# Optimization experiments

Measured on AMD Instinct MI355X. Metric: run time of the kernel, lower is better.

## Reference

```python
"""Hybrid bidirectional encoder trunk: DEPTH layers, each made of three sandwich-normalised sub-layers.

  1. parallel head-group token mixer: one combined input projection whose columns are partitioned
     among (A) windowed grouped-query softmax attention (+-128 tokens, banded 128-blocks, learned
     per-head sink logit, shared T5 relative-position bias), (B) bidirectional chunked gated linear
     attention (GLA, low-rank forget gate, per-head group norm, swish output gate) and (C) a centred
     width-4 depthwise conv followed by a bidirectional Griffin RG-LRU with a GeLU gate branch;
     head-group outputs are concatenated and sent through one output projection.
  2. cross-attention (4 heads) from the sequence into 256 fixed memory tokens.
  3. dense squared-ReLU MLP (hidden 4*D_MODEL).
Inputs : x (BATCH, SEQ, D_MODEL) float32, mem (BATCH, 256, D_MODEL) float32, plus per-layer weights.
Output : (BATCH, SEQ, D_MODEL).
"""
import math
import jax, jax.numpy as jnp
from jax import lax
import numpy as np

D_MODEL = 2048
BATCH = 4
SEQ = 2048
DEPTH = 4

MEM_LEN = 256
A_HEAD_DIM = 128
A_HEADS = D_MODEL // 256
A_KV_HEADS = A_HEADS // 4
A_GROUP = A_HEADS // A_KV_HEADS
WINDOW = 128
BLOCK = 128
N_BUCKETS = 32
MAX_DISTANCE = 128
B_HEADS = D_MODEL // 512
B_KEY_DIM = 64
B_VAL_DIM = 128
GATE_RANK = 16
GATE_TAU = 16.0
GLA_CHUNK = 16
C_WIDTH = D_MODEL // 4
C_BLOCKS = 4
C_BLOCK_DIM = C_WIDTH // C_BLOCKS
CONV_WIDTH = 4
CONV_LEFT = 2
LRU_C = 8.0
X_HEADS = 4
X_HEAD_DIM = D_MODEL // X_HEADS
D_FF = 4 * D_MODEL
EPS = 1e-6
NEG_INF = -1e30

A_Q = A_HEADS * A_HEAD_DIM
A_KV = A_KV_HEADS * A_HEAD_DIM
B_QK = B_HEADS * B_KEY_DIM
B_V = B_HEADS * B_VAL_DIM
SPLIT_SIZES = (A_Q, A_KV, A_KV, B_QK, B_QK, B_V, B_V, GATE_RANK, GATE_RANK, C_WIDTH, C_WIDTH)
D_IN = sum(SPLIT_SIZES)
D_MIX = A_Q + B_V + C_WIDTH


def rmsnorm(x, g):
    xf = x.astype(jnp.float32)
    y = xf * lax.rsqrt(jnp.mean(jnp.square(xf), axis=-1, keepdims=True) + EPS)
    return (y * g.astype(jnp.float32)).astype(x.dtype)


def t5_bucket(rel):
    nb = N_BUCKETS // 2
    max_exact = nb // 2
    ret = jnp.where(rel > 0, nb, 0)
    n = jnp.abs(rel)
    nf = jnp.maximum(n, 1).astype(jnp.float32)
    large = max_exact + (jnp.log(nf / max_exact) / math.log(MAX_DISTANCE / max_exact)
                         * (nb - max_exact)).astype(jnp.int32)
    large = jnp.minimum(large, nb - 1)
    return ret + jnp.where(n < max_exact, n, large)


def windowed_gqa(q, k, v, rel_table, sink):
    bsz, seq = q.shape[:2]
    nblk = seq // BLOCK
    qb = q.reshape(bsz, nblk, BLOCK, A_KV_HEADS, A_GROUP, A_HEAD_DIM)

    def band(t):
        tp = jnp.pad(t, ((0, 0), (BLOCK, BLOCK), (0, 0), (0, 0)))
        tp = tp.reshape(bsz, nblk + 2, BLOCK, A_KV_HEADS, A_HEAD_DIM)
        return jnp.concatenate([tp[:, :-2], tp[:, 1:-1], tp[:, 2:]], axis=2)

    kb, vb = band(k), band(v)
    s = jnp.einsum('bnqhgd,bnkhd->bnhgqk', qb, kb).astype(jnp.float32) * (A_HEAD_DIM ** -0.5)
    qi = jnp.arange(BLOCK)[:, None]
    kj = jnp.arange(3 * BLOCK)[None, :]
    rel = kj - BLOCK - qi
    bias = rel_table.astype(jnp.float32)[t5_bucket(rel)]
    bias = jnp.transpose(bias, (2, 0, 1)).reshape(A_KV_HEADS, A_GROUP, BLOCK, 3 * BLOCK)
    kpos = jnp.arange(nblk)[:, None] * BLOCK + jnp.arange(3 * BLOCK)[None, :] - BLOCK
    valid = (jnp.abs(rel) <= WINDOW)[None] & ((kpos >= 0) & (kpos < seq))[:, None, :]
    s = jnp.where(valid[None, :, None, None], s + bias, NEG_INF)
    sink_col = jnp.broadcast_to(sink.astype(jnp.float32).reshape(A_KV_HEADS, A_GROUP, 1, 1),
                                s.shape[:-1] + (1,))
    p = jax.nn.softmax(jnp.concatenate([s, sink_col], axis=-1), axis=-1)[..., :-1]
    o = jnp.einsum('bnhgqk,bnkhd->bnqhgd', p.astype(v.dtype), vb)
    return o.reshape(bsz, seq, A_Q)


def gla_chunked(q, k, v, log_a, inclusive):
    bsz, nh, seq, dk = q.shape
    dv = v.shape[-1]
    nc = seq // GLA_CHUNK
    q = q.reshape(bsz, nh, nc, GLA_CHUNK, dk)
    k = k.reshape(bsz, nh, nc, GLA_CHUNK, dk)
    log_a = log_a.reshape(bsz, nh, nc, GLA_CHUNK, dk)
    v = v.reshape(bsz, nh, nc, GLA_CHUNK, dv)
    b = jnp.cumsum(log_a, axis=3)
    idx = jnp.arange(GLA_CHUNK)
    mask = (idx[:, None] >= idx[None, :]) if inclusive else (idx[:, None] > idx[None, :])
    m3 = mask[:, :, None]
    diff = b[:, :, :, :, None, :] - b[:, :, :, None, :, :]
    decay = jnp.where(m3, jnp.exp(jnp.where(m3, diff, 0.0)), 0.0)
    attn = jnp.einsum('bhnid,bhnjd,bhnijd->bhnij', q, k, decay)
    o = jnp.einsum('bhnij,bhnjd->bhnid', attn, v)
    b_last = b[:, :, :, -1, :]
    u = jnp.einsum('bhncd,bhnce->bhnde', k * jnp.exp(b_last[:, :, :, None, :] - b), v)

    def step(state, xs):
        dec, un = xs
        return dec[..., None] * state + un, state

    s0 = jnp.zeros((bsz, nh, dk, dv), jnp.float32)
    _, s_prev = lax.scan(step, s0, (jnp.moveaxis(jnp.exp(b_last), 2, 0), jnp.moveaxis(u, 2, 0)))
    s_prev = jnp.moveaxis(s_prev, 0, 2)
    o = o + jnp.einsum('bhncd,bhnde->bhnce', q * jnp.exp(b), s_prev)
    return o.reshape(bsz, nh, seq, dv)


def gla_mixer(q, k, v, g, zf, zb, w2f, b2f, w2b, b2b, gn):
    bsz, seq = q.shape[:2]
    f32 = jnp.float32

    def heads(t, d):
        return t.astype(f32).reshape(bsz, seq, B_HEADS, d).transpose(0, 2, 1, 3)

    qh = heads(q, B_KEY_DIM) * (B_KEY_DIM ** -0.5)
    kh = heads(k, B_KEY_DIM)
    vh = heads(v, B_VAL_DIM)
    la_f = heads(jax.nn.log_sigmoid(zf.astype(f32) @ w2f.astype(f32) + b2f.astype(f32)) / GATE_TAU, B_KEY_DIM)
    la_b = heads(jax.nn.log_sigmoid(zb.astype(f32) @ w2b.astype(f32) + b2b.astype(f32)) / GATE_TAU, B_KEY_DIM)
    o_f = gla_chunked(qh, kh, vh, la_f, True)
    flip = lambda t: jnp.flip(t, axis=2)
    o_b = flip(gla_chunked(flip(qh), flip(kh), flip(vh), flip(la_b), False))
    o = o_f + o_b
    o = o * lax.rsqrt(jnp.mean(jnp.square(o), axis=-1, keepdims=True) + EPS)
    o = o.transpose(0, 2, 1, 3).reshape(bsz, seq, B_V) * gn.astype(f32)
    return (o * jax.nn.silu(g.astype(f32))).astype(q.dtype)


def linear_scan(a, u, reverse):
    def combine(l, r):
        return (l[0] * r[0], r[0] * l[1] + r[1])
    _, h = lax.associative_scan(combine, (a, u), reverse=reverse, axis=1)
    return h


def rglru_mixer(xc, y, conv_w, conv_b, w_a, b_a, w_x, b_x, lam):
    bsz, seq, _ = xc.shape
    f32 = jnp.float32
    xp = jnp.pad(xc, ((0, 0), (CONV_LEFT, CONV_WIDTH - 1 - CONV_LEFT), (0, 0)))
    xconv = sum(xp[:, j:j + seq] * conv_w[j] for j in range(CONV_WIDTH)) + conv_b
    xf = xconv.astype(f32)
    xblk = xf.reshape(bsz, seq, C_BLOCKS, C_BLOCK_DIM)
    r = jax.nn.sigmoid(jnp.einsum('btgi,sgij->sbtgj', xblk, w_a.astype(f32)).reshape(2, bsz, seq, C_WIDTH)
                       + b_a.astype(f32)[:, None, None])
    i = jax.nn.sigmoid(jnp.einsum('btgi,sgij->sbtgj', xblk, w_x.astype(f32)).reshape(2, bsz, seq, C_WIDTH)
                       + b_x.astype(f32)[:, None, None])
    log_a = -LRU_C * r * jax.nn.softplus(-lam.astype(f32))[:, None, None]
    a = jnp.exp(log_a)
    u = jnp.sqrt(-jnp.expm1(2.0 * log_a)) * (i * xf[None])
    h = linear_scan(a[0], u[0], False) + linear_scan(a[1], u[1], True)
    return (h * jax.nn.gelu(y.astype(f32))).astype(xc.dtype)


def cross_attention(xn, memn, wq, wk, wv, wo):
    bsz, seq, _ = xn.shape
    mlen = memn.shape[1]
    q = (xn @ wq).reshape(bsz, seq, X_HEADS, X_HEAD_DIM)
    k = (memn @ wk).reshape(bsz, mlen, X_HEADS, X_HEAD_DIM)
    v = (memn @ wv).reshape(bsz, mlen, X_HEADS, X_HEAD_DIM)
    s = jnp.einsum('bthd,bmhd->bhtm', q, k).astype(jnp.float32) * (X_HEAD_DIM ** -0.5)
    p = jax.nn.softmax(s, axis=-1)
    o = jnp.einsum('bhtm,bmhd->bthd', p.astype(v.dtype), v).reshape(bsz, seq, D_MODEL)
    return o @ wo


def setup_inputs(seed: int = 0) -> dict:
    key = jax.random.key(seed)
    ks = jax.random.split(key, 32)
    f32 = jnp.float32
    L = DEPTH

    def nrm(k, shape, scale):
        return jax.random.normal(k, shape, f32) * scale

    def gain(k, shape):
        return 1.0 + 0.05 * jax.random.normal(k, shape, f32)

    a_init = jax.random.uniform(ks[17], (L, 2, C_WIDTH), f32, 0.9, 0.999) ** (1.0 / LRU_C)
    lru_lambda = jnp.log(a_init) - jnp.log1p(-a_init)
    return {
        'x': nrm(ks[0], (BATCH, SEQ, D_MODEL), 1.0),
        'mem': nrm(ks[1], (BATCH, MEM_LEN, D_MODEL), 1.0),
        'rel_bias': nrm(ks[2], (N_BUCKETS, A_HEADS), 0.5),
        'w_in': nrm(ks[3], (L, D_MODEL, D_IN), D_MODEL ** -0.5),
        'w_out': nrm(ks[4], (L, D_MIX, D_MODEL), D_MIX ** -0.5),
        'attn_sink': nrm(ks[5], (L, A_HEADS), 0.5),
        'gla_w2_f': nrm(ks[6], (L, GATE_RANK, B_QK), GATE_RANK ** -0.5),
        'gla_b2_f': nrm(ks[7], (L, B_QK), 0.1),
        'gla_w2_b': nrm(ks[8], (L, GATE_RANK, B_QK), GATE_RANK ** -0.5),
        'gla_b2_b': nrm(ks[9], (L, B_QK), 0.1),
        'gla_norm': gain(ks[10], (L, B_V)),
        'conv_w': nrm(ks[11], (L, CONV_WIDTH, C_WIDTH), CONV_WIDTH ** -0.5),
        'conv_b': nrm(ks[12], (L, C_WIDTH), 0.02),
        'lru_wa': nrm(ks[13], (L, 2, C_BLOCKS, C_BLOCK_DIM, C_BLOCK_DIM), C_BLOCK_DIM ** -0.5),
        'lru_ba': nrm(ks[14], (L, 2, C_WIDTH), 0.1),
        'lru_wx': nrm(ks[15], (L, 2, C_BLOCKS, C_BLOCK_DIM, C_BLOCK_DIM), C_BLOCK_DIM ** -0.5),
        'lru_bx': nrm(ks[16], (L, 2, C_WIDTH), 0.1),
        'lru_lambda': lru_lambda,
        'xq': nrm(ks[18], (L, D_MODEL, D_MODEL), D_MODEL ** -0.5),
        'xk': nrm(ks[19], (L, D_MODEL, D_MODEL), D_MODEL ** -0.5),
        'xv': nrm(ks[20], (L, D_MODEL, D_MODEL), D_MODEL ** -0.5),
        'xo': nrm(ks[21], (L, D_MODEL, D_MODEL), D_MODEL ** -0.5),
        'w_up': nrm(ks[22], (L, D_MODEL, D_FF), D_MODEL ** -0.5),
        'w_down': nrm(ks[23], (L, D_FF, D_MODEL), D_FF ** -0.5),
        'norm_mix_pre': gain(ks[24], (L, D_MODEL)),
        'norm_mix_post': gain(ks[25], (L, D_MODEL)),
        'norm_mem': gain(ks[26], (L, D_MODEL)),
        'norm_x_pre': gain(ks[27], (L, D_MODEL)),
        'norm_x_post': gain(ks[28], (L, D_MODEL)),
        'norm_ff_pre': gain(ks[29], (L, D_MODEL)),
        'norm_ff_post': gain(ks[30], (L, D_MODEL)),
    }


def reference(x, mem, rel_bias, w_in, w_out, attn_sink, gla_w2_f, gla_b2_f, gla_w2_b, gla_b2_b,
              gla_norm, conv_w, conv_b, lru_wa, lru_ba, lru_wx, lru_bx, lru_lambda,
              xq, xk, xv, xo, w_up, w_down, norm_mix_pre, norm_mix_post, norm_mem,
              norm_x_pre, norm_x_post, norm_ff_pre, norm_ff_post):
    bsz, seq, _ = x.shape
    offsets = np.cumsum(SPLIT_SIZES)[:-1].tolist()
    for l in range(DEPTH):
        h = rmsnorm(x, norm_mix_pre[l])
        aq, ak, av, bq, bk, bv, bg, zf, zb, cx, cy = jnp.split(h @ w_in[l], offsets, axis=-1)
        oa = windowed_gqa(aq.reshape(bsz, seq, A_HEADS, A_HEAD_DIM),
                          ak.reshape(bsz, seq, A_KV_HEADS, A_HEAD_DIM),
                          av.reshape(bsz, seq, A_KV_HEADS, A_HEAD_DIM),
                          rel_bias, attn_sink[l])
        ob = gla_mixer(bq, bk, bv, bg, zf, zb, gla_w2_f[l], gla_b2_f[l], gla_w2_b[l], gla_b2_b[l], gla_norm[l])
        oc = rglru_mixer(cx, cy, conv_w[l], conv_b[l], lru_wa[l], lru_ba[l], lru_wx[l], lru_bx[l], lru_lambda[l])
        mixed = jnp.concatenate([oa, ob.astype(oa.dtype), oc.astype(oa.dtype)], axis=-1) @ w_out[l]
        x = x + rmsnorm(mixed, norm_mix_post[l])
        h = rmsnorm(x, norm_x_pre[l])
        memn = rmsnorm(mem, norm_mem[l])
        x = x + rmsnorm(cross_attention(h, memn, xq[l], xk[l], xv[l], xo[l]), norm_x_post[l])
        h = rmsnorm(x, norm_ff_pre[l])
        ff = jnp.square(jax.nn.relu(h @ w_up[l])) @ w_down[l]
        x = x + rmsnorm(ff, norm_ff_post[l])
    return x
```

## Files before the change

### kernel.hip

```cpp
#include <hip/hip_runtime.h>
#include <cstdint>
#include <cstdio>

namespace pg8 {
#define PG8_LAS __attribute__((address_space(3)))
typedef unsigned short bf16_t;
typedef short bf16x8 __attribute__((ext_vector_type(8)));
typedef float f32x4 __attribute__((ext_vector_type(4)));
typedef unsigned u32x4 __attribute__((ext_vector_type(4)));
constexpr int BM = 256, BK = 64, HALF = 128, HTB = HALF * BK * 2  , STAGE_BYTES = 8 * HTB, NXCD = 8, WGM = 8;

__host__ __device__ __forceinline__ int lds_byte(int r, int c) { const int st = (r >> 4) * 2 + (c >> 5), rr = r & 15, cc = c & 31, ob = rr * 64 + cc * 2; return st * 1024 + (ob ^ (((ob >> 9) & 1) << 5)); }
__host__ __device__ __forceinline__ void stage_rc(int b, int& R, int& C) { const int st = b / 1024, sb = b % 1024, swz = sb ^ (((sb >> 9) & 1) << 5); R = (st >> 1) * 16 + swz / 64; C = (st & 1) * 32 + (swz % 64) / 2; }
__host__ __device__ __forceinline__ int perm32(int rho) { const int n = rho >> 4, i = rho & 15; return 8 * (i >> 2) + 4 * n + (i & 3); }

struct Unit { int pm, pn, om, on, kind; };
struct Gemm { const bf16_t* A; const bf16_t* Bt; int M, N, K; };

struct StaticOrder {
    int nM, nN, nwg, G, c;
    __host__ __device__ void init(int M, int N, int G_, int c_) { nM = M / BM; nN = N / BM; nwg = nM * nN; G = G_; c = c_; }
    __host__ __device__ bool next(int i, Unit& u) const {
        const long L = (long)i * G + c; if (L >= nwg) return false;
        int wgid = (int)L; { const int q = nwg / NXCD, r = nwg % NXCD, xcd = wgid % NXCD, off = wgid / NXCD; wgid = (xcd < r ? xcd * (q + 1) : r * (q + 1) + (xcd - r) * q) + off; }
        const int nig = WGM * nN, gid = wgid / nig, fm = gid * WGM, gsz = (nM - fm) < WGM ? (nM - fm) : WGM;
        u.pm = fm + ((wgid % nig) % gsz); u.pn = (wgid % nig) / gsz; u.om = u.pm; u.on = u.pn; u.kind = 0; return true;
    }
    __device__ __forceinline__ void a_ready(const Unit&) const {}
    __device__ __forceinline__ void done(const Unit&) const {}
};
struct KvOrder {
    int G, c, NL, l0, memn_p0, memn_ps, xk_p0, xv_p0, w_ps;
    __host__ __device__ bool next(int i, Unit& u) const {
        const long L = (long)i * G + c; if (L >= (long)NL * 64) return false;
        const int l = (int)L / 64, r = (int)L % 64;
        if (r < 32) { const int pm = r & 3, pn = r >> 2; u.kind = 0; u.pm = memn_p0 + l * memn_ps + pm; u.pn = xk_p0 + l * w_ps + pn; u.om = (l0 + l) * 4 + pm; u.on = pn; }
        else { const int q = r - 32, pm = q & 7, pn = q >> 3; u.kind = 1; u.pm = xv_p0 + l * w_ps + pm; u.pn = memn_p0 + l * memn_ps + pn; u.om = (l0 + l) * 8 + pm; u.on = pn; }
        return true;
    }
    __device__ __forceinline__ void a_ready(const Unit&) const {}
    __device__ __forceinline__ void done(const Unit&) const {}
};

__device__ __forceinline__ unsigned cvt_pk_bf16(float lo, float hi) { unsigned r; asm volatile("v_cvt_pk_bf16_f32 %0, %1, %2" : "=v"(r) : "v"(lo), "v"(hi)); return r; }

template <int ACT  > struct EpiBf16 {
    static constexpr bool PERM = true, AFTER_DRAIN = false;
    bf16_t* O; int ldc; bf16_t* O1; int ldc1; const float* rs;
    __device__ __forceinline__ void operator()(const f32x4 (&acc)[2][2][4][2], const Unit& u, int wr, int wc, int fr, int fq) const {
        bf16_t* base = u.kind ? O1 : O; const int ld = u.kind ? ldc1 : ldc;
        const int row0 = u.om * BM + wr * 64 + fr, col0 = u.on * BM + wc * 32 + 8 * fq;
#pragma unroll
        for (int ai = 0; ai < 2; ++ai)
#pragma unroll
            for (int m = 0; m < 4; ++m) { bf16_t* rowp = base + (size_t)(row0 + ai * HALF + m * 16) * ld + col0;
                const float sc = rs ? rs[row0 + ai * HALF + m * 16] : 1.f;
#pragma unroll
                for (int bj = 0; bj < 2; ++bj) { f32x4 v0 = acc[ai][bj][m][0] * sc, v1 = acc[ai][bj][m][1] * sc;
                    if (ACT == 1) {
#pragma unroll
                        for (int j = 0; j < 4; ++j) { const float a = fmaxf(v0[j], 0.f), b = fmaxf(v1[j], 0.f); v0[j] = a * a; v1[j] = b * b; } }
                    u32x4 w; w.x = cvt_pk_bf16(v0[0], v0[1]); w.y = cvt_pk_bf16(v0[2], v0[3]); w.z = cvt_pk_bf16(v1[0], v1[1]); w.w = cvt_pk_bf16(v1[2], v1[3]);
                    *(u32x4*)(rowp + bj * HALF) = w; } }
    }
};
struct EpiF32 {
    static constexpr bool PERM = false, AFTER_DRAIN = false;
    float* C; int ldc;
    __device__ __forceinline__ void operator()(const f32x4 (&acc)[2][2][4][2], const Unit& u, int wr, int wc, int fr, int fq) const {
        const int row0 = u.om * BM + wr * 64 + fr, col0 = u.on * BM + wc * 32 + 4 * fq;
#pragma unroll
        for (int ai = 0; ai < 2; ++ai)
#pragma unroll
            for (int m = 0; m < 4; ++m) { float* rowp = C + (size_t)(row0 + ai * HALF + m * 16) * ldc + col0;
#pragma unroll
                for (int bj = 0; bj < 2; ++bj)
#pragma unroll
                    for (int n = 0; n < 2; ++n) *(f32x4*)(rowp + bj * HALF + n * 16) = acc[ai][bj][m][n]; }
    }
};

template <class Epi, class Sched, bool ALIGN_EPI = false, bool SP2 = false>
__device__ __forceinline__ void gemm_phase(PG8_LAS unsigned char* lds, const Gemm g, const Sched& S, const Epi& E, const int tid_in) {
    int tid_ = tid_in; asm volatile("" : "+v"(tid_));
    const int tid = tid_, wid = __builtin_amdgcn_readfirstlane(tid >> 6), lane = tid & 63, wr = wid >> 2, wc = wid & 3, fr = lane & 15, fq = lane >> 4;
    const int K = g.K, nt = K / BK;
    unsigned voffA[2], voffB[2];
#pragma unroll
    for (int i = 0; i < 2; ++i) { int R, C; stage_rc(tid * 16 + i * 8192, R, C); const int Rb = Epi::PERM ? ((R & ~31) + perm32(R & 31)) : R;
        voffA[i] = (unsigned)(R * K + C) * 2u; voffB[i] = (unsigned)(Rb * K + C) * 2u; }
    const size_t kstep = (size_t)(BK * 2);
    const size_t hstep = (size_t)HALF * K * 2;
    const size_t tstep = 2 * hstep;
    const unsigned ldsw = (unsigned)wid * 1024u;
    const int aoff = lds_byte(wr * 64 + fr, fq * 8), boff = lds_byte(wc * 32 + fr, fq * 8);
#define PG8_SA(b, h) (((b) * 2 + (h)) * HTB)
#define PG8_SB(b, h) ((4 + (b) * 2 + (h)) * HTB)
#define PG8_STAGE(bufoff, gbase, voff) do { _Pragma("unroll") for (int _i = 0; _i < 2; ++_i) \
        __builtin_amdgcn_global_load_lds((const unsigned*)((const char*)(gbase) + (voff)[_i]), (PG8_LAS unsigned*)(lds + (bufoff) + ldsw + _i * 8192), 16, 0, 0); } while (0)
#define PG8_LDA(dst, b, h) do { _Pragma("unroll") for (int m = 0; m < 4; ++m) _Pragma("unroll") for (int k = 0; k < 2; ++k) dst[m][k] = *(const PG8_LAS bf16x8*)(lds + PG8_SA(b, h) + aoff + m * 2048 + k * 1024); } while (0)
#define PG8_LDB(dst, b, h) do { _Pragma("unroll") for (int n = 0; n < 2; ++n) _Pragma("unroll") for (int k = 0; k < 2; ++k) dst[n][k] = *(const PG8_LAS bf16x8*)(lds + PG8_SB(b, h) + boff + n * 2048 + k * 1024); } while (0)
#define PG8_MMA(ai, bj, At, Bt) do { __builtin_amdgcn_s_setprio(1); _Pragma("unroll") for (int m = 0; m < 4; ++m) _Pragma("unroll") for (int n = 0; n < 2; ++n) _Pragma("unroll") for (int k = 0; k < 2; ++k) \
        acc[ai][bj][m][n] = __builtin_amdgcn_mfma_f32_16x16x32_bf16(Bt[n][k], At[m][k], acc[ai][bj][m][n], 0, 0, 0); __builtin_amdgcn_s_setprio(0); } while (0)
#define PG8_WAIT_V(n) asm volatile("s_waitcnt vmcnt(" #n ")" ::: "memory")
#define PG8_WAIT_L(n) asm volatile("s_waitcnt lgkmcnt(" #n ")" ::: "memory")
#define PG8_BAR __builtin_amdgcn_s_barrier()
#define PG8_SCHED __builtin_amdgcn_sched_barrier(0)
    Unit cur, nxt; int ui = 0;
    if (!S.next(0, cur)) return;
    f32x4 acc[2][2][4][2];
#pragma unroll
    for (int a = 0; a < 2; ++a)
#pragma unroll
        for (int b = 0; b < 2; ++b)
#pragma unroll
            for (int m = 0; m < 4; ++m)
#pragma unroll
                for (int n = 0; n < 2; ++n) acc[a][b][m][n] = (f32x4){0.f, 0.f, 0.f, 0.f};
    bf16x8 At[4][2], B0[2][2], B1[2][2];
    const char* cA = (const char*)g.A + (size_t)cur.pm * tstep; const char* cB = (const char*)g.Bt + (size_t)cur.pn * tstep;
    S.a_ready(cur);
    if constexpr (SP2) {
        PG8_STAGE(PG8_SB(0, 0), cB, voffB); PG8_STAGE(PG8_SB(0, 1), cB + hstep, voffB); PG8_STAGE(PG8_SA(0, 0), cA, voffA); PG8_STAGE(PG8_SA(0, 1), cA + hstep, voffA);
        if (wr == 1) PG8_BAR;
        PG8_WAIT_V(2); PG8_BAR;
        PG8_STAGE(PG8_SB(1, 0), cB + kstep, voffB); PG8_STAGE(PG8_SA(1, 0), cA + kstep, voffA); PG8_STAGE(PG8_SB(1, 1), cB + hstep + kstep, voffB);
        PG8_WAIT_V(6); PG8_BAR;
    } else {
        PG8_STAGE(PG8_SB(0, 0), cB, voffB); PG8_STAGE(PG8_SA(0, 0), cA, voffA); PG8_STAGE(PG8_SB(0, 1), cB + hstep, voffB); PG8_STAGE(PG8_SA(0, 1), cA + hstep, voffA);
        if (wr == 1) PG8_BAR;
        PG8_WAIT_V(4); PG8_BAR;
        PG8_STAGE(PG8_SB(1, 0), cB + kstep, voffB); PG8_STAGE(PG8_SA(1, 0), cA + kstep, voffA); PG8_STAGE(PG8_SB(1, 1), cB + hstep + kstep, voffB);
        PG8_WAIT_V(6); PG8_BAR;
    }
    for (;;) {
        const bool has_next = S.next(ui + 1, nxt);
        const char* nA = has_next ? (const char*)g.A + (size_t)nxt.pm * tstep : cA; const char* nB = has_next ? (const char*)g.Bt + (size_t)nxt.pn * tstep : cB;
        for (int t = 0; t < nt; t += 2) {
            const bool last = (t == nt - 2);
            const char* a1 = cA + (size_t)(t + 1) * kstep;
            const char* a2 = last ? nA : cA + (size_t)(t + 2) * kstep; const char* b2 = last ? nB : cB + (size_t)(t + 2) * kstep;
            const char* a3 = a2 + kstep; const char* b3 = b2 + kstep;
            if (last && has_next) S.a_ready(nxt);
            if constexpr (SP2) {
            PG8_LDB(B0, 0, 0); PG8_LDB(B1, 0, 1); PG8_SCHED; PG8_LDA(At, 0, 0); PG8_STAGE(PG8_SA(1, 1), a1 + hstep, voffA);
            PG8_WAIT_V(8); PG8_WAIT_L(0); PG8_BAR; PG8_MMA(0, 0, At, B0); PG8_MMA(0, 1, At, B1); PG8_BAR; PG8_SCHED;
            PG8_LDA(At, 0, 1); PG8_STAGE(PG8_SB(0, 0), b2, voffB); PG8_STAGE(PG8_SB(0, 1), b2 + hstep, voffB); PG8_STAGE(PG8_SA(0, 0), a2, voffA);
            PG8_WAIT_V(8); PG8_WAIT_L(0); PG8_BAR; PG8_MMA(1, 0, At, B0); PG8_MMA(1, 1, At, B1); PG8_BAR; PG8_SCHED;
            PG8_LDB(B0, 1, 0); PG8_LDB(B1, 1, 1); PG8_SCHED; PG8_LDA(At, 1, 0); PG8_STAGE(PG8_SA(0, 1), a2 + hstep, voffA);
            PG8_WAIT_V(8); PG8_WAIT_L(0); PG8_BAR; PG8_MMA(0, 0, At, B0); PG8_MMA(0, 1, At, B1); PG8_BAR; PG8_SCHED;
            PG8_LDA(At, 1, 1); PG8_STAGE(PG8_SB(1, 0), b3, voffB); PG8_STAGE(PG8_SB(1, 1), b3 + hstep, voffB); PG8_STAGE(PG8_SA(1, 0), a3, voffA);
            PG8_WAIT_V(8); PG8_WAIT_L(0); PG8_BAR; PG8_MMA(1, 0, At, B0); PG8_MMA(1, 1, At, B1); PG8_BAR; PG8_SCHED;
            } else {
            PG8_LDB(B0, 0, 0); PG8_SCHED; PG8_LDA(At, 0, 0); PG8_STAGE(PG8_SA(1, 1), a1 + hstep, voffA);
            PG8_WAIT_L(8); PG8_BAR; PG8_WAIT_L(0); PG8_MMA(0, 0, At, B0); PG8_BAR; PG8_SCHED;
            PG8_LDB(B1, 0, 1); PG8_STAGE(PG8_SB(0, 0), b2, voffB);
            PG8_BAR; PG8_WAIT_L(0); PG8_MMA(0, 1, At, B1); PG8_BAR;
            PG8_LDA(At, 0, 1); PG8_STAGE(PG8_SA(0, 0), a2, voffA);
            PG8_BAR; PG8_WAIT_L(0); PG8_MMA(1, 0, At, B0); PG8_BAR; PG8_SCHED;
            PG8_STAGE(PG8_SB(0, 1), b2 + hstep, voffB);
            PG8_WAIT_V(6); PG8_BAR; PG8_MMA(1, 1, At, B1); PG8_BAR;
            PG8_LDB(B0, 1, 0); PG8_SCHED; PG8_LDA(At, 1, 0); PG8_STAGE(PG8_SA(0, 1), a2 + hstep, voffA);
            PG8_WAIT_L(8); PG8_BAR; PG8_WAIT_L(0); PG8_MMA(0, 0, At, B0); PG8_BAR; PG8_SCHED;
            PG8_LDB(B1, 1, 1); PG8_STAGE(PG8_SB(1, 0), b3, voffB);
            PG8_BAR; PG8_WAIT_L(0); PG8_MMA(0, 1, At, B1); PG8_BAR;
            PG8_LDA(At, 1, 1); PG8_STAGE(PG8_SA(1, 0), a3, voffA);
            PG8_BAR; PG8_WAIT_L(0); PG8_MMA(1, 0, At, B0); PG8_BAR; PG8_SCHED;
            PG8_STAGE(PG8_SB(1, 1), b3 + hstep, voffB);
            PG8_WAIT_V(6); PG8_BAR; PG8_MMA(1, 1, At, B1); PG8_BAR;
            }
        }
        if constexpr (ALIGN_EPI) { if (wr == 0) PG8_BAR; }
        if constexpr (!Epi::AFTER_DRAIN) { E(acc, cur, wr, wc, fr, fq); S.done(cur); }
        if (!has_next) break;
#pragma unroll
        for (int a = 0; a < 2; ++a)
#pragma unroll
            for (int b = 0; b < 2; ++b)
#pragma unroll
                for (int m = 0; m < 4; ++m)
#pragma unroll
                    for (int n = 0; n < 2; ++n) acc[a][b][m][n] = (f32x4){0.f, 0.f, 0.f, 0.f};
        cur = nxt; cA = nA; cB = nB; ++ui;
        if constexpr (ALIGN_EPI) { if (wr == 1) PG8_BAR; }
    }
    PG8_WAIT_V(0);
    if constexpr (!ALIGN_EPI) { if (wr == 0) PG8_BAR; }
    PG8_BAR;
    if constexpr (Epi::AFTER_DRAIN) { E.fused(acc, cur, wr, wc, fr, fq, lds, wid, lane); S.done(cur); }
#undef PG8_SA
#undef PG8_SB
#undef PG8_STAGE
#undef PG8_LDA
#undef PG8_LDB
#undef PG8_MMA
#undef PG8_WAIT_V
#undef PG8_WAIT_L
#undef PG8_BAR
#undef PG8_SCHED
}
}

constexpr int D = 2048, BATCH = 4, SEQ = 2048, DEPTH = 4, M = BATCH * SEQ, MEM_LEN = 256, MM = BATCH * MEM_LEN;
constexpr int DIN = 4128, DFF = 8192;
constexpr int O_AQ = 0, O_AK = 1024, O_AV = 1280, O_BQ = 1536, O_BK = 1792, O_BV = 2048, O_BG = 2560, O_ZF = 3072, O_ZB = 3088, O_CX = 3104, O_CY = 3616;
constexpr int NPB = 4096;
constexpr int PB_CX = 3072, PB_CY = 3584;
constexpr float EPS = 1e-6f;
constexpr int NWAVES = 8, NTHREADS = 512;

#ifndef PROBE_REP
#define PROBE_REP 0
#endif
#ifndef NWL
#define NWL 4
#endif
constexpr size_t MiB = 1u << 20;
constexpr size_t WS_CTL = 0, CTL_ZERO_BYTES = 1 * MiB;
constexpr size_t WS_W = 1 * MiB, WL_BYTES = 121 * MiB;
constexpr size_t WL_IN = 0, WL_OUT = 16 * MiB, WL_XQ = 24 * MiB, WL_XK = 32 * MiB, WL_XV = 40 * MiB, WL_XO = 48 * MiB, WL_UP = 56 * MiB, WL_DOWN = 88 * MiB, WL_Z = 120 * MiB, WL_LRUG = 120 * MiB + 256 * 1024;
constexpr size_t WS_XN = WS_W + NWL * WL_BYTES;
constexpr size_t WS_MEMN = WS_XN + 32 * MiB;
constexpr size_t WS_KX = WS_MEMN + 16 * MiB;
constexpr size_t WS_VT = WS_KX + 16 * MiB;
constexpr size_t WS_Y = WS_VT + 16 * MiB;
constexpr size_t WS_Z = WS_Y + 64 * MiB;
constexpr size_t WS_BIG = WS_Z + 1 * MiB;
constexpr size_t WS_PB = WS_BIG;
constexpr size_t WS_MIX = WS_BIG + 64 * MiB;
constexpr size_t WS_GLAU = WS_BIG + 96 * MiB;
constexpr size_t WS_MISC = WS_BIG + 128 * MiB;
constexpr size_t WS_H = WS_BIG;
constexpr size_t WS_Q = WS_BIG, WS_O = WS_BIG + 32 * MiB;
constexpr size_t WS_END = WS_BIG + 136 * MiB;
constexpr int CW_TMO = 0, CW_BAR = 4096;

constexpr int RING_OFF = 0, RING_BYTES = 131072, SCR_BYTES = 143360;
constexpr int LDSCTL_OFF = SCR_BYTES, MISC_OFF = LDSCTL_OFF + 320;
constexpr int LDS_BYTES = 147456;

#define GAS __attribute__((address_space(1)))
#define LAS __attribute__((address_space(3)))
typedef unsigned short bf16;
typedef unsigned v4u __attribute__((ext_vector_type(4)));
typedef unsigned v2u __attribute__((ext_vector_type(2)));
typedef float f32x4 __attribute__((ext_vector_type(4)));
typedef short bf16x8 __attribute__((ext_vector_type(8)));
typedef short s16x4 __attribute__((ext_vector_type(4)));
#define LDS_WAIT() asm volatile("s_waitcnt lgkmcnt(0)" ::: "memory")
#define VM_WAIT() asm volatile("s_waitcnt vmcnt(0)" ::: "memory")
__device__ __forceinline__ unsigned f2bf(float f) { unsigned u = __builtin_bit_cast(unsigned, f); return (u + 0x7fffu + ((u >> 16) & 1u)) >> 16; }
__device__ __forceinline__ unsigned pk2(float lo, float hi) { return f2bf(lo) | (f2bf(hi) << 16); }
__device__ __forceinline__ float bf2f(unsigned short b) { return __builtin_bit_cast(float, (unsigned)b << 16); }
__device__ __forceinline__ float wave_sum(float v) {
#pragma unroll
    for (int o = 1; o < 64; o <<= 1) v += __shfl_xor(v, o);
    return v;
}
__device__ __forceinline__ float wave_max(float v) {
#pragma unroll
    for (int o = 1; o < 64; o <<= 1) v = fmaxf(v, __shfl_xor(v, o));
    return v;
}
__device__ __forceinline__ float sigmoidf_(float x) { return __builtin_amdgcn_rcpf(1.f + __builtin_amdgcn_exp2f(-1.4426950408889634f * x)); }
__device__ __forceinline__ float softplusf_(float x) { return fmaxf(x, 0.f) + 0.6931471805599453f * __builtin_amdgcn_logf(1.f + __builtin_amdgcn_exp2f(-1.4426950408889634f * fabsf(x))); }
__device__ __forceinline__ float gelu_tanh(float x) { return x * sigmoidf_(1.5957691216057308f * (x + 0.044715f * x * x * x)); }
__device__ __forceinline__ int t5_bucket(int rel) {
    const int ret = rel > 0 ? 16 : 0; const int n = rel < 0 ? -rel : rel;
    if (n < 8) return ret + n;
    int k = 0; while (k < 7 && (64 << (k + 1)) <= n * n) ++k;
    return ret + 8 + k;
}

struct Frame {
    LAS unsigned char* lds;
    int tid, lane, wave, G, bx;
};

__device__ __forceinline__ void p0_transpose_item(const float* W, int K, int N, int c0, bf16* WT, int r0, int nblk, const float* gk, LAS float* scr, int item, int lane) {
    const int kb = item / nblk, nb = item % nblk, k0 = 64 * kb, n0 = 32 * nb;
#pragma unroll 8
    for (int i = 0; i < 32; ++i) { const int kk = 2 * i + (lane >> 5); const float gs = gk ? gk[k0 + kk] : 1.f; scr[kk * 33 + (lane & 31)] = W[(size_t)(k0 + kk) * N + c0 + n0 + (lane & 31)] * gs; }
    LDS_WAIT(); asm volatile("" ::: "memory");
    const int c = lane & 7;
#pragma unroll
    for (int j = 0; j < 4; ++j) { const int n = (lane >> 3) + 8 * j; const LAS float* s = scr + (8 * c) * 33 + n;
        v4u o; o.x = pk2(s[0 * 33], s[1 * 33]); o.y = pk2(s[2 * 33], s[3 * 33]); o.z = pk2(s[4 * 33], s[5 * 33]); o.w = pk2(s[6 * 33], s[7 * 33]);
        *(GAS v4u*)(WT + (size_t)(r0 + n0 + n) * K + k0 + 8 * c) = o; }
    LDS_WAIT(); asm volatile("" ::: "memory");
}
struct ConvSeg { const float* W; int K, N, c0, ncols; bf16* WT; int r0; const float* gain; };
__device__ __forceinline__ int seg_items(const ConvSeg& s) { return (s.K / 64) * (s.ncols / 32); }

__device__ __forceinline__ void norm_row(int lane, const float* src, const float* g, bf16* xn, float* copy_dst) {
    const GAS f32x4* xr = (const GAS f32x4*)src + lane; const GAS f32x4* gr = (const GAS f32x4*)g + lane;
    f32x4 v[8]; float s = 0.f;
#pragma unroll
    for (int j = 0; j < 8; ++j) { v[j] = xr[64 * j]; s += (v[j].x * v[j].x + v[j].y * v[j].y) + (v[j].z * v[j].z + v[j].w * v[j].w); }
    const float r = rsqrtf(wave_sum(s) * (1.f / D) + EPS);
    GAS v2u* o8 = (GAS v2u*)xn + lane;
#pragma unroll
    for (int j = 0; j < 8; ++j) { const f32x4 gg = gr[64 * j]; v2u w; w.x = pk2(v[j].x * r * gg.x, v[j].y * r * gg.y); w.y = pk2(v[j].z * r * gg.z, v[j].w * r * gg.w); o8[64 * j] = w;
        if (copy_dst) ((GAS f32x4*)copy_dst + lane)[64 * j] = v[j]; }
}
__device__ __forceinline__ void init_row(int lane, const float* x, bf16* xb, float* rs) {
    const GAS f32x4* xr = (const GAS f32x4*)x; GAS v4u* ob = (GAS v4u*)xb;
    float s = 0.f;
#pragma unroll
    for (int j = 0; j < 4; ++j) { const int ch = lane + 64 * j; const f32x4 a = xr[2 * ch], b = xr[2 * ch + 1];
        s += (a.x * a.x + a.y * a.y) + (a.z * a.z + a.w * a.w) + (b.x * b.x + b.y * b.y) + (b.z * b.z + b.w * b.w);
        v4u w; w.x = pk2(a.x, a.y); w.y = pk2(a.z, a.w); w.z = pk2(b.x, b.y); w.w = pk2(b.z, b.w); ob[ch] = w; }
    s = wave_sum(s);
    if (lane == 0) *rs = rsqrtf(s * (1.f / D) + EPS);
}
__device__ __forceinline__ void resid_row(int lane, bf16* xb, const bf16* y, const float* g1, float* rs, float* outf) {
    GAS v4u* xr = (GAS v4u*)xb; const GAS v4u* yr = (const GAS v4u*)y; const GAS f32x4* gr = (const GAS f32x4*)g1;
    v4u xv[4], yv[4]; float s = 0.f;
#pragma unroll
    for (int j = 0; j < 4; ++j) { const int ch = lane + 64 * j; xv[j] = xr[ch]; yv[j] = yr[ch]; }
#pragma unroll
    for (int j = 0; j < 4; ++j) { const unsigned yy[4] = {yv[j].x, yv[j].y, yv[j].z, yv[j].w};
#pragma unroll
        for (int e = 0; e < 4; ++e) { const float a = bf2f((unsigned short)(yy[e] & 0xffffu)), b = bf2f((unsigned short)(yy[e] >> 16)); s += a * a + b * b; } }
    const float r = rsqrtf(wave_sum(s) * (1.f / D) + EPS);
    float s2 = 0.f;
#pragma unroll
    for (int j = 0; j < 4; ++j) { const int ch = lane + 64 * j; const f32x4 ga = gr[2 * ch], gb = gr[2 * ch + 1];
        const float gg[8] = {ga.x, ga.y, ga.z, ga.w, gb.x, gb.y, gb.z, gb.w};
        const unsigned yy[4] = {yv[j].x, yv[j].y, yv[j].z, yv[j].w}, xx[4] = {xv[j].x, xv[j].y, xv[j].z, xv[j].w};
        float xn[8];
#pragma unroll
        for (int e = 0; e < 4; ++e) {
            xn[2 * e] = bf2f((unsigned short)(xx[e] & 0xffffu)) + bf2f((unsigned short)(yy[e] & 0xffffu)) * r * gg[2 * e];
            xn[2 * e + 1] = bf2f((unsigned short)(xx[e] >> 16)) + bf2f((unsigned short)(yy[e] >> 16)) * r * gg[2 * e + 1];
            s2 += xn[2 * e] * xn[2 * e] + xn[2 * e + 1] * xn[2 * e + 1]; }
        v4u w; w.x = pk2(xn[0], xn[1]); w.y = pk2(xn[2], xn[3]); w.z = pk2(xn[4], xn[5]); w.w = pk2(xn[6], xn[7]); xr[ch] = w;
        if (outf) { GAS f32x4* of = (GAS f32x4*)outf; of[2 * ch] = (f32x4){xn[0], xn[1], xn[2], xn[3]}; of[2 * ch + 1] = (f32x4){xn[4], xn[5], xn[6], xn[7]}; } }
    s2 = wave_sum(s2);
    if (lane == 0) *rs = rsqrtf(s2 * (1.f / D) + EPS);
}
template <int NR>
__device__ __forceinline__ void resid_rows(int lane, bf16* xb0, const bf16* y0, size_t stride_el, const float* g1, float* rs0, size_t rs_stride, float* outf0) {
    v4u xv[NR][4], yv[NR][4];
#pragma unroll
    for (int i = 0; i < NR; ++i)
#pragma unroll
        for (int j = 0; j < 4; ++j) { const int ch = lane + 64 * j; xv[i][j] = ((const GAS v4u*)(xb0 + i * stride_el))[ch]; yv[i][j] = ((const GAS v4u*)(y0 + i * stride_el))[ch]; }
    f32x4 ga[4], gb[4];
#pragma unroll
    for (int j = 0; j < 4; ++j) { const int ch = lane + 64 * j; ga[j] = ((const GAS f32x4*)g1)[2 * ch]; gb[j] = ((const GAS f32x4*)g1)[2 * ch + 1]; }
#pragma unroll
    for (int i = 0; i < NR; ++i) {
        float s = 0.f;
#pragma unroll
        for (int j = 0; j < 4; ++j) { const unsigned yy[4] = {yv[i][j].x, yv[i][j].y, yv[i][j].z, yv[i][j].w};
#pragma unroll
            for (int e = 0; e < 4; ++e) { const float a = bf2f((unsigned short)(yy[e] & 0xffffu)), b = bf2f((unsigned short)(yy[e] >> 16)); s += a * a + b * b; } }
        const float r = rsqrtf(wave_sum(s) * (1.f / D) + EPS);
        float s2 = 0.f;
        GAS v4u* xr = (GAS v4u*)(xb0 + i * stride_el);
#pragma unroll
        for (int j = 0; j < 4; ++j) { const int ch = lane + 64 * j;
            const float gg[8] = {ga[j].x, ga[j].y, ga[j].z, ga[j].w, gb[j].x, gb[j].y, gb[j].z, gb[j].w};
            const unsigned yy[4] = {yv[i][j].x, yv[i][j].y, yv[i][j].z, yv[i][j].w}, xx[4] = {xv[i][j].x, xv[i][j].y, xv[i][j].z, xv[i][j].w};
            float xn[8];
#pragma unroll
            for (int e = 0; e < 4; ++e) {
                xn[2 * e] = bf2f((unsigned short)(xx[e] & 0xffffu)) + bf2f((unsigned short)(yy[e] & 0xffffu)) * r * gg[2 * e];
                xn[2 * e + 1] = bf2f((unsigned short)(xx[e] >> 16)) + bf2f((unsigned short)(yy[e] >> 16)) * r * gg[2 * e + 1];
                s2 += xn[2 * e] * xn[2 * e] + xn[2 * e + 1] * xn[2 * e + 1]; }
            v4u w; w.x = pk2(xn[0], xn[1]); w.y = pk2(xn[2], xn[3]); w.z = pk2(xn[4], xn[5]); w.w = pk2(xn[6], xn[7]); xr[ch] = w;
            if (outf0) { GAS f32x4* of = (GAS f32x4*)(outf0 + i * stride_el); of[2 * ch] = (f32x4){xn[0], xn[1], xn[2], xn[3]}; of[2 * ch + 1] = (f32x4){xn[4], xn[5], xn[6], xn[7]}; } }
        s2 = wave_sum(s2);
        if (lane == 0) rs0[i * rs_stride] = rsqrtf(s2 * (1.f / D) + EPS);
    }
}
__device__ __forceinline__ void zgemm(const Frame& F, const bf16* XN, const bf16* WZ, const float* RS, float* Z) {
    const int lane = F.lane, g = lane >> 4, c = lane & 15;
    for (int tile = F.wave * F.G + F.bx; tile < (M / 16) * 2; tile += NWAVES * F.G) {
        const int rt = tile >> 1, ct = tile & 1;
        const bf16* ap = XN + (size_t)(rt * 16 + c) * D + g * 8;
        const bf16* bp = WZ + (size_t)(ct * 16 + c) * D + g * 8;
        f32x4 acc = {0.f, 0.f, 0.f, 0.f};
#pragma unroll 8
        for (int ks = 0; ks < D / 32; ++ks) { const bf16x8 a = *(const GAS bf16x8*)(ap + ks * 32); const bf16x8 b = *(const GAS bf16x8*)(bp + ks * 32); acc = __builtin_amdgcn_mfma_f32_16x16x32_bf16(a, b, acc, 0, 0, 0); }
#pragma unroll
        for (int r = 0; r < 4; ++r) Z[(size_t)(rt * 16 + 4 * g + r) * 32 + ct * 16 + c] = acc[r] * RS[rt * 16 + 4 * g + r];
    }
}

#define XB_TMO      128
#define XB_XCNT(j)  (256  + 64 * (j))
#define XB_XSUB(j)  (1280 + 64 * (j))
#define XB_XGEN(j)  (2304 + 64 * (j))
#define XB_TOP      3328
#define XB_TOPGEN   3392
#define XCD_BAR_WORDS 3456
#define XB_SPIN_CAP (1u << 18)
#define LAS __attribute__((address_space(3)))

__device__ __forceinline__ unsigned xb_ld(unsigned* p)              { return __hip_atomic_load(p, __ATOMIC_RELAXED, __HIP_MEMORY_SCOPE_AGENT); }
__device__ __forceinline__ unsigned xb_add(unsigned* p, unsigned v) { return __hip_atomic_fetch_add(p, v, __ATOMIC_RELAXED, __HIP_MEMORY_SCOPE_AGENT); }
__device__ __forceinline__ unsigned xb_xcc_id() { return (unsigned)__builtin_amdgcn_s_getreg((3 << 11) | 20) & 0xFu; }
#define XB_SPIN(cond, bar) do { unsigned _sp = 0; while (cond) { __builtin_amdgcn_s_sleep(1); \
    if ((++_sp & 255u) == 0u) { if (xb_ld(&(bar)[XB_TMO])) break; if (_sp > XB_SPIN_CAP) { atomicAdd(&(bar)[XB_TMO], 1u); break; } } } } while (0)

struct XcdBarrier {
    unsigned* bar; unsigned x;
    volatile LAS unsigned* st;
};

__device__ __forceinline__ XcdBarrier xcd_barrier_post(unsigned* bar, volatile LAS unsigned* st) {
    XcdBarrier b; b.bar = bar; b.x = xb_xcc_id(); b.st = st;
    if (threadIdx.x == 0) (void)xb_add(&bar[XB_XCNT(b.x)], 1u);
    return b;
}
__device__ __forceinline__ void xcd_barrier_complete(unsigned* bar, unsigned x, unsigned& nloc, unsigned& nx) {
    const unsigned G = gridDim.x * gridDim.y * gridDim.z;
    unsigned sum, cnt, mine, sp = 0u;
    for (;;) {
        sum = 0u; cnt = 0u; mine = 0u;
#pragma unroll
        for (unsigned j = 0; j < 16; ++j) { const unsigned c = xb_ld(&bar[XB_XCNT(j)]); sum += c; cnt += (c > 0u) ? 1u : 0u; mine = (j == x) ? c : mine; }
        if (sum == G) break;
        __builtin_amdgcn_s_sleep(1);
        if ((++sp & 255u) == 0u) { if (xb_ld(&bar[XB_TMO])) break; if (sp > XB_SPIN_CAP) { atomicAdd(&bar[XB_TMO], 1u); break; } }
    }
    nloc = mine > 0u ? mine : 1u; nx = cnt > 0u ? cnt : 1u;
}

__device__ __forceinline__ void xcd_barrier(const XcdBarrier& b) {
    asm volatile("s_waitcnt vmcnt(0)" ::: "memory");
    __syncthreads();
    if (threadIdx.x == 0) {
        unsigned* bar = b.bar;
        __builtin_amdgcn_s_waitcnt(0);
        unsigned nloc = b.st[0], nx = b.st[1];
        if (nloc == 0u) { xcd_barrier_complete(bar, b.x, nloc, nx); b.st[0] = nloc; b.st[1] = nx; }
        const unsigned old = xb_add(&bar[XB_XSUB(b.x)], 1u);
        const unsigned gen = old / nloc;
        if (old + 1u == (gen + 1u) * nloc) {
            __builtin_amdgcn_fence(__ATOMIC_RELEASE, "agent");
            asm volatile("s_waitcnt vmcnt(0)" ::: "memory");
            const unsigned og = xb_add(&bar[XB_TOP], 1u);
            const unsigned tg = og / nx;
            if (og + 1u == (tg + 1u) * nx) xb_add(&bar[XB_TOPGEN], 1u);
            else XB_SPIN(xb_ld(&bar[XB_TOPGEN]) == tg, bar);
            __builtin_amdgcn_fence(__ATOMIC_ACQUIRE, "agent");
            xb_add(&bar[XB_XGEN(b.x)], 1u);
            asm volatile("s_waitcnt vmcnt(0)" ::: "memory");
        } else {
            XB_SPIN(xb_ld(&bar[XB_XGEN(b.x)]) == gen, bar);
            __builtin_amdgcn_fence(__ATOMIC_ACQUIRE, "agent");
            asm volatile("s_waitcnt vmcnt(0)" ::: "memory");
        }
    }
    __syncthreads();
}
constexpr size_t MISC_DEC = 3 * MiB;
constexpr int GL_Z = 0, GL_TF = 8192, GL_TB = 10240, GL_VI = 12288, GL_A = 29696, GL_B = 38912, GL_P = 48128, GL_SI = 57344, GL_OF = 74752;
__device__ __forceinline__ bf16x8 tr_frag(LAS unsigned char* p, int stride4) {
    const s16x4 lo = __builtin_amdgcn_ds_read_tr16_b64_v4i16((LAS s16x4*)p);
    const s16x4 hi = __builtin_amdgcn_ds_read_tr16_b64_v4i16((LAS s16x4*)(p + stride4));
    return __builtin_shufflevector(lo, hi, 0, 1, 2, 3, 4, 5, 6, 7);
}
struct GlaW { float wf[16], wb[16], bfv, bbv; };
__device__ __forceinline__ void gla_load_w(GlaW& W, int k, int h, const float* __restrict__ w2f, const float* __restrict__ b2f, const float* __restrict__ w2b, const float* __restrict__ b2b) {
#pragma unroll
    for (int r = 0; r < 16; ++r) { W.wf[r] = w2f[r * 256 + h * 64 + k]; W.wb[r] = w2b[r * 256 + h * 64 + k]; }
    W.bfv = b2f[h * 64 + k]; W.bbv = b2b[h * 64 + k];
}
__device__ __forceinline__ void gla_gates(const Frame& F, const f32x4 zreg, const GlaW& W, float (&cf)[8], float (&cb)[8], float& totf, float& totb) {
    LAS float* ZS = (LAS float*)(F.lds + GL_Z); LAS float* TF = (LAS float*)(F.lds + GL_TF); LAS float* TB = (LAS float*)(F.lds + GL_TB);
    const int tid = F.tid, k = tid & 63, tg = F.wave;
    ((LAS f32x4*)ZS)[tid] = zreg;
    __syncthreads();
#pragma unroll
    for (int i = 0; i < 8; ++i) { const int t = tg * 8 + i; float af = W.bfv, ab = W.bbv;
#pragma unroll
        for (int r = 0; r < 16; ++r) { af += ZS[t * 32 + r] * W.wf[r]; ab += ZS[t * 32 + 16 + r] * W.wb[r]; }
        cf[i] = -softplusf_(-af) * 0.0625f; cb[i] = -softplusf_(-ab) * 0.0625f; }
#pragma unroll
    for (int i = 1; i < 8; ++i) cf[i] += cf[i - 1];
#pragma unroll
    for (int i = 6; i >= 0; --i) cb[i] += cb[i + 1];
    TF[tg * 64 + k] = cf[7]; TB[tg * 64 + k] = cb[0];
    __syncthreads();
    float ef = 0.f, eb = 0.f; totf = 0.f; totb = 0.f;
#pragma unroll
    for (int g2 = 0; g2 < 8; ++g2) { const float a = TF[g2 * 64 + k], bq = TB[g2 * 64 + k]; totf += a; totb += bq; ef += (g2 < tg) ? a : 0.f; eb += (g2 > tg) ? bq : 0.f; }
#pragma unroll
    for (int i = 0; i < 8; ++i) { cf[i] += ef; cb[i] += eb; }
}
__device__ __forceinline__ void gla_load_v(const Frame& F, const bf16* __restrict__ PB, size_t m0, int h, v4u (&vr)[2]) {
#pragma unroll
    for (int i = 0; i < 2; ++i) { const int ch = F.tid + NTHREADS * i, row = ch >> 4, col = ch & 15; vr[i] = *(const GAS v4u*)(PB + (m0 + row) * NPB + O_BV + h * 128 + col * 8); }
}
__device__ __forceinline__ void gla_store_v(const Frame& F, const v4u (&vr)[2]) {
    LAS unsigned char* VI = F.lds + GL_VI;
#pragma unroll
    for (int i = 0; i < 2; ++i) { const int ch = F.tid + NTHREADS * i, row = ch >> 4, col = ch & 15; *(LAS v4u*)(VI + row * 272 + col * 16) = vr[i]; }
}
__device__ __forceinline__ void gla_u_phase(const Frame& F, const bf16* __restrict__ PB, const float* __restrict__ Z, const float* __restrict__ w2f, const float* __restrict__ b2f,
                                            const float* __restrict__ w2b, const float* __restrict__ b2b, float* __restrict__ U, float* __restrict__ DEC) {
    const int tid = F.tid, lane = F.lane, g = lane >> 4, c = lane & 15, w = F.wave, k = tid & 63, tg = F.wave;
    LAS unsigned char* VI = F.lds + GL_VI;
    GlaW W; int h_loaded = -1;
    for (int unit = F.bx; unit < BATCH * 4 * 32; unit += F.G) {
        const int b = unit >> 7, h = (unit >> 5) & 3, n = unit & 31;
        const size_t m0 = (size_t)b * SEQ + n * 64;
        if (h != h_loaded) { gla_load_w(W, k, h, w2f, b2f, w2b, b2b); h_loaded = h; }
        const f32x4 zreg = ((const GAS f32x4*)(Z + m0 * 32))[tid];
        unsigned short kraw[8];
#pragma unroll
        for (int i = 0; i < 8; ++i) kraw[i] = PB[(m0 + tg * 8 + i) * NPB + O_BK + h * 64 + k];
        v4u vr[2]; gla_load_v(F, PB, m0, h, vr);
        __syncthreads();
        float cf[8], cb[8], totf, totb;
        gla_gates(F, zreg, W, cf, cb, totf, totb);
#pragma unroll
        for (int i = 0; i < 8; ++i) { const int t = tg * 8 + i; const float kk = bf2f(kraw[i]);
            *(LAS unsigned short*)(F.lds + GL_A + t * 144 + k * 2) = (unsigned short)f2bf(kk * __expf(totf - cf[i]));
            *(LAS unsigned short*)(F.lds + GL_B + t * 144 + k * 2) = (unsigned short)f2bf(kk * __expf(totb - cb[i])); }
        const size_t ub = (size_t)(b * 4 + h) * 32 + n;
        if (tg == 0) { DEC[ub * 64 + k] = __expf(totf); DEC[(ub + 512) * 64 + k] = __expf(totb); }
        gla_store_v(F, vr);
        __syncthreads();
        bf16x8 vf[2];
#pragma unroll
        for (int ts = 0; ts < 2; ++ts) vf[ts] = tr_frag(VI + (32 * ts + 8 * g + (c >> 2)) * 272 + (16 * w + 4 * (c & 3)) * 2, 4 * 272);
#pragma unroll
        for (int d = 0; d < 2; ++d) {
            LAS unsigned char* KS = F.lds + (d ? GL_B : GL_A);
            float* Ud = U + (ub + (size_t)d * 512) * 8192;
#pragma unroll
            for (int kt = 0; kt < 4; ++kt) {
                f32x4 acc = {0.f, 0.f, 0.f, 0.f};
#pragma unroll
                for (int ts = 0; ts < 2; ++ts) { const bf16x8 af = tr_frag(KS + (32 * ts + 8 * g + (c >> 2)) * 144 + (16 * kt + 4 * (c & 3)) * 2, 4 * 144);
                    acc = __builtin_amdgcn_mfma_f32_16x16x32_bf16(af, vf[ts], acc, 0, 0, 0); }
#pragma unroll
                for (int r = 0; r < 4; ++r) Ud[(16 * kt + 4 * g + r) * 128 + 16 * w + c] = acc[r];
            }
        }
    }
}
__device__ __forceinline__ void gla_state_phase(const Frame& F, float* __restrict__ U, const float* __restrict__ DEC) {
    typedef float f32x2 __attribute__((ext_vector_type(2)));
    for (int id = F.bx * NTHREADS + F.tid; id < 32 * 64 * 64; id += F.G * NTHREADS) {
        const int seq = id >> 12, k = (id >> 6) & 63, e2 = id & 63, d = seq >> 4, bh = seq & 15;
        GAS f32x2* p0 = (GAS f32x2*)(U + ((size_t)d * 512 + bh * 32) * 8192 + k * 128) + e2;
        const float* d0 = DEC + ((size_t)d * 512 + bh * 32) * 64 + k;
        f32x2 u[32]; float dc[32];
#pragma unroll
        for (int n = 0; n < 32; ++n) { u[n] = p0[(size_t)n * 4096]; dc[n] = d0[n * 64]; }
        f32x2 S = {0.f, 0.f};
        if (d == 0) {
#pragma unroll
            for (int n = 0; n < 32; ++n) { const f32x2 t = u[n]; u[n] = S; S = S * dc[n] + t; }
        } else {
#pragma unroll
            for (int n = 31; n >= 0; --n) { const f32x2 t = u[n]; u[n] = S; S = S * dc[n] + t; }
        }
#pragma unroll
        for (int n = 0; n < 32; ++n) p0[(size_t)n * 4096] = u[n];
    }
}
__device__ __forceinline__ void gla_o_phase(const Frame& F, const bf16* __restrict__ PB, const float* __restrict__ Z, const float* __restrict__ w2f, const float* __restrict__ b2f,
                                            const float* __restrict__ w2b, const float* __restrict__ b2b, const float* __restrict__ U, const float* __restrict__ gn, bf16* __restrict__ MIX) {
    const int tid = F.tid, lane = F.lane, g = lane >> 4, c = lane & 15, w = F.wave, k = tid & 63, tg = F.wave;
    LAS unsigned char* VI = F.lds + GL_VI; LAS unsigned char* QI = F.lds + GL_A; LAS unsigned char* KI = F.lds + GL_B; LAS unsigned char* PI = F.lds + GL_P; LAS unsigned char* SI = F.lds + GL_SI;
    LAS float* OF = (LAS float*)(F.lds + GL_OF);
    GlaW W; int h_loaded = -1;
    for (int unit = F.bx; unit < BATCH * 4 * 32; unit += F.G) {
        const int b = unit >> 7, h = (unit >> 5) & 3, n = unit & 31;
        const size_t m0 = (size_t)b * SEQ + n * 64;
        const size_t ub = (size_t)(b * 4 + h) * 32 + n;
        if (h != h_loaded) { gla_load_w(W, k, h, w2f, b2f, w2b, b2b); h_loaded = h; }
        const f32x4 zreg = ((const GAS f32x4*)(Z + m0 * 32))[tid];
        unsigned short qraw[8], kraw[8];
#pragma unroll
        for (int i = 0; i < 8; ++i) { qraw[i] = PB[(m0 + tg * 8 + i) * NPB + O_BQ + h * 64 + k]; kraw[i] = PB[(m0 + tg * 8 + i) * NPB + O_BK + h * 64 + k]; }
        v4u vr[2]; gla_load_v(F, PB, m0, h, vr);
        f32x4 sreg[2][4];
#pragma unroll
        for (int d = 0; d < 2; ++d) { const GAS f32x4* sp = (const GAS f32x4*)(U + (ub + (size_t)d * 512) * 8192 + (tid >> 3) * 128 + (tid & 7) * 16);
#pragma unroll
            for (int q4 = 0; q4 < 4; ++q4) sreg[d][q4] = sp[q4]; }
        const v4u g0 = *(const GAS v4u*)(PB + (m0 + (tid >> 3)) * NPB + O_BG + h * 128 + (tid & 7) * 16), g1 = *(const GAS v4u*)(PB + (m0 + (tid >> 3)) * NPB + O_BG + h * 128 + (tid & 7) * 16 + 8);
        __syncthreads();
        float cf[8], cb[8], totf, totb;
        gla_gates(F, zreg, W, cf, cb, totf, totb);
        float qv[8], kv[8];
#pragma unroll
        for (int i = 0; i < 8; ++i) { qv[i] = bf2f(qraw[i]) * 0.125f; kv[i] = bf2f(kraw[i]); }
        gla_store_v(F, vr);
        f32x4 acc[4];
#pragma unroll
        for (int tt = 0; tt < 4; ++tt) acc[tt] = (f32x4){0.f, 0.f, 0.f, 0.f};
#pragma unroll
        for (int d = 0; d < 2; ++d) {
            __syncthreads();
#pragma unroll
            for (int i = 0; i < 8; ++i) { const int t = tg * 8 + i; const float cc = d ? cb[i] : cf[i];
                *(LAS unsigned short*)(QI + t * 144 + k * 2) = (unsigned short)f2bf(qv[i] * __expf(cc));
                *(LAS unsigned short*)(KI + t * 144 + k * 2) = (unsigned short)f2bf(kv[i] * __expf(-cc)); }
            {   const int row = tid >> 3, c16 = (tid & 7) * 16;
                const f32x4 s0 = sreg[d][0], s1 = sreg[d][1], s2 = sreg[d][2], s3 = sreg[d][3];
                v4u o0, o1; o0.x = pk2(s0.x, s0.y); o0.y = pk2(s0.z, s0.w); o0.z = pk2(s1.x, s1.y); o0.w = pk2(s1.z, s1.w); o1.x = pk2(s2.x, s2.y); o1.y = pk2(s2.z, s2.w); o1.z = pk2(s3.x, s3.y); o1.w = pk2(s3.z, s3.w);
                *(LAS v4u*)(SI + row * 272 + c16 * 2) = o0; *(LAS v4u*)(SI + row * 272 + c16 * 2 + 16) = o1; }
            __syncthreads();
#pragma unroll
            for (int q2 = 0; q2 < 2; ++q2) {
                const int id = 2 * w + q2, tt = id >> 2, jt = id & 3;
                f32x4 p = {0.f, 0.f, 0.f, 0.f};
#pragma unroll
                for (int ks = 0; ks < 2; ++ks) { const bf16x8 a = *(const LAS bf16x8*)(QI + (16 * tt + c) * 144 + ks * 64 + g * 16), bb = *(const LAS bf16x8*)(KI + (16 * jt + c) * 144 + ks * 64 + g * 16);
                    p = __builtin_amdgcn_mfma_f32_16x16x32_bf16(a, bb, p, 0, 0, 0); }
#pragma unroll
                for (int r = 0; r < 4; ++r) { const int t = 16 * tt + 4 * g + r, j = 16 * jt + c; const bool keep = d ? (j > t) : (j <= t);
                    *(LAS unsigned short*)(PI + t * 144 + j * 2) = (unsigned short)f2bf(keep ? p[r] : 0.f); }
            }
            __syncthreads();
            bf16x8 vf[2], sf[2];
#pragma unroll
            for (int s2 = 0; s2 < 2; ++s2) { vf[s2] = tr_frag(VI + (32 * s2 + 8 * g + (c >> 2)) * 272 + (16 * w + 4 * (c & 3)) * 2, 4 * 272);
                sf[s2] = tr_frag(SI + (32 * s2 + 8 * g + (c >> 2)) * 272 + (16 * w + 4 * (c & 3)) * 2, 4 * 272); }
#pragma unroll
            for (int tt = 0; tt < 4; ++tt)
#pragma unroll
                for (int s2 = 0; s2 < 2; ++s2) { const bf16x8 pa = *(const LAS bf16x8*)(PI + (16 * tt + c) * 144 + s2 * 64 + g * 16), qa = *(const LAS bf16x8*)(QI + (16 * tt + c) * 144 + s2 * 64 + g * 16);
                    acc[tt] = __builtin_amdgcn_mfma_f32_16x16x32_bf16(pa, vf[s2], acc[tt], 0, 0, 0);
                    acc[tt] = __builtin_amdgcn_mfma_f32_16x16x32_bf16(qa, sf[s2], acc[tt], 0, 0, 0); }
        }
#pragma unroll
        for (int tt = 0; tt < 4; ++tt)
#pragma unroll
            for (int r = 0; r < 4; ++r) OF[(16 * tt + 4 * g + r) * 132 + 16 * w + c] = acc[tt][r];
        __syncthreads();
        {   const int t = tid >> 3, c16 = (tid & 7) * 16;
            float o[16]; float ss = 0.f;
#pragma unroll
            for (int e = 0; e < 16; ++e) { o[e] = OF[t * 132 + c16 + e]; ss += o[e] * o[e]; }
            ss += __shfl_xor(ss, 1); ss += __shfl_xor(ss, 2); ss += __shfl_xor(ss, 4);
            const float rs = rsqrtf(ss * (1.f / 128.f) + EPS);
            const unsigned gg[8] = {g0.x, g0.y, g0.z, g0.w, g1.x, g1.y, g1.z, g1.w};
            unsigned oo[8];
#pragma unroll
            for (int e = 0; e < 8; ++e) { const float ga = bf2f((unsigned short)(gg[e] & 0xffffu)), gb = bf2f((unsigned short)(gg[e] >> 16));
                oo[e] = pk2(o[2 * e] * rs * gn[h * 128 + c16 + 2 * e] * (ga * sigmoidf_(ga)), o[2 * e + 1] * rs * gn[h * 128 + c16 + 2 * e + 1] * (gb * sigmoidf_(gb))); }
            v4u o0, o1; o0.x = oo[0]; o0.y = oo[1]; o0.z = oo[2]; o0.w = oo[3]; o1.x = oo[4]; o1.y = oo[5]; o1.z = oo[6]; o1.w = oo[7];
            *(GAS v4u*)(MIX + (m0 + t) * D + 1024 + h * 128 + c16) = o0; *(GAS v4u*)(MIX + (m0 + t) * D + 1024 + h * 128 + c16 + 8) = o1;
        }
    }
}
constexpr int LRU_LD = 132;
constexpr size_t MISC_CAR_A = 0, MISC_CAR_H = 1 * MiB, MISC_CIN = 2 * MiB, MISC_RS = 4 * MiB;
template <bool FINAL>
__device__ __forceinline__ void lru_phase(const Frame& F, const bf16* __restrict__ PB, const bf16* __restrict__ LRUG, const float* __restrict__ cw, const float* __restrict__ cb,
                                          const float* __restrict__ ba, const float* __restrict__ bx, const float* __restrict__ lam, float* __restrict__ CAR_A, float* __restrict__ CAR_H,
                                          const float* __restrict__ CIN, bf16* __restrict__ MIX) {
    LAS float* XF = (LAS float*)(F.lds);
    LAS float* AS = (LAS float*)(F.lds + 33792);
    LAS float* US = (LAS float*)(F.lds + 2 * 33792);
    LAS unsigned char* XB = F.lds + 3 * 33792;
    const int tid = F.tid, lane = F.lane, g4 = lane >> 4, c = lane & 15, w = F.wave;
    const bool g_const = (F.G & 3) == 0;
    int g_loaded = -1;
    bf16x8 waf[2][4], wxf[2][4]; float bav[2], bxv[2], spv[2], w0[4], w1[4], cb0 = 0.f, cb1 = 0.f;
    for (int unit = F.bx; unit < BATCH * 32 * 4; unit += F.G) {
        const int b = unit >> 7, n = (unit >> 2) & 31, g = unit & 3, t0 = n * 64;
        if (!g_const || g != g_loaded) {
            const int j = 16 * w + c, chj = g * 128 + j;
#pragma unroll
            for (int s = 0; s < 2; ++s) {
                const bf16* wap = LRUG + ((size_t)((s * 2 + 0) * 4 + g) * 128 + j) * 128 + g4 * 8;
                const bf16* wxp = LRUG + ((size_t)((s * 2 + 1) * 4 + g) * 128 + j) * 128 + g4 * 8;
#pragma unroll
                for (int ks = 0; ks < 4; ++ks) { waf[s][ks] = *(const GAS bf16x8*)(wap + ks * 32); wxf[s][ks] = *(const GAS bf16x8*)(wxp + ks * 32); }
                bav[s] = ba[s * 512 + chj]; bxv[s] = bx[s * 512 + chj]; spv[s] = softplusf_(-lam[s * 512 + chj]);
            }
            const int ch = g * 128 + 2 * (tid & 63);
#pragma unroll
            for (int jj = 0; jj < 4; ++jj) { w0[jj] = cw[jj * 512 + ch]; w1[jj] = cw[jj * 512 + ch + 1]; }
            cb0 = cb[ch]; cb1 = cb[ch + 1];
            g_loaded = g;
        }
        __syncthreads();
        {
            const int ch2 = tid & 63, tb = (tid >> 6) * 8, ch = g * 128 + 2 * ch2;
            const float b0 = cb0, b1 = cb1;
            float x0[11], x1[11];
#pragma unroll
            for (int i = 0; i < 11; ++i) { const int t = t0 + tb - 2 + i; unsigned v = 0u; if (t >= 0 && t < SEQ) v = *(const GAS unsigned*)(PB + (size_t)(b * SEQ + t) * NPB + PB_CX + ch);
                x0[i] = bf2f((unsigned short)(v & 0xffffu)); x1[i] = bf2f((unsigned short)(v >> 16)); }
#pragma unroll
            for (int r = 0; r < 8; ++r) { float y0 = b0, y1 = b1;
#pragma unroll
                for (int j = 0; j < 4; ++j) { y0 += x0[r + j] * w0[j]; y1 += x1[r + j] * w1[j]; }
                XF[(tb + r) * LRU_LD + 2 * ch2] = y0; XF[(tb + r) * LRU_LD + 2 * ch2 + 1] = y1;
                *(LAS unsigned*)(XB + (tb + r) * 272 + ch2 * 4) = pk2(y0, y1); }
        }
        __syncthreads();
#pragma unroll
        for (int s = 0; s < 2; ++s) {
            {
                const int j = 16 * w + c;
                LAS float* U = s == 0 ? US : XF;
#pragma unroll
                for (int tt = 0; tt < 4; ++tt) {
                    f32x4 ga = {0.f, 0.f, 0.f, 0.f}, gx = {0.f, 0.f, 0.f, 0.f};
#pragma unroll
                    for (int ks = 0; ks < 4; ++ks) { const bf16x8 xf = *(const LAS bf16x8*)(XB + (16 * tt + c) * 272 + ks * 64 + g4 * 16);
                        ga = __builtin_amdgcn_mfma_f32_16x16x32_bf16(xf, waf[s][ks], ga, 0, 0, 0); gx = __builtin_amdgcn_mfma_f32_16x16x32_bf16(xf, wxf[s][ks], gx, 0, 0, 0); }
#pragma unroll
                    for (int r = 0; r < 4; ++r) { const int t = 16 * tt + 4 * g4 + r;
                        const float rg = sigmoidf_(ga[r] + bav[s]), ig = sigmoidf_(gx[r] + bxv[s]);
                        const float a = __builtin_amdgcn_exp2f(-8.f * 1.4426950408889634f * rg * spv[s]);
                        const float xv = XF[t * LRU_LD + j];
                        AS[t * LRU_LD + j] = a; U[t * LRU_LD + j] = __builtin_amdgcn_sqrtf(fmaxf(1.f - a * a, 0.f)) * (ig * xv); }
                }
            }
            __syncthreads();
            if (tid < 128) {
                LAS float* U = s == 0 ? US : XF;
                const size_t ci = ((size_t)((s * BATCH + b) * 32 + n)) * 512 + g * 128 + tid;
                float h = FINAL ? CIN[ci] : 0.f, ap = 1.f;
#pragma unroll 8
                for (int st = 0; st < 64; ++st) { const int t = s ? 63 - st : st; const float a = AS[t * LRU_LD + tid], u = U[t * LRU_LD + tid]; h = a * h + u; ap *= a;
                    if (FINAL) { if (s == 0) US[t * LRU_LD + tid] = h; else US[t * LRU_LD + tid] += h; } }
                if (!FINAL) { CAR_A[ci] = ap; CAR_H[ci] = h; }
            }
            __syncthreads();
        }
        if (FINAL) {
            const int t = tid >> 3, c16 = (tid & 7) * 16;
            const size_t m = (size_t)b * SEQ + t0 + t;
            const v4u y0 = *(const GAS v4u*)(PB + m * NPB + PB_CY + g * 128 + c16), y1 = *(const GAS v4u*)(PB + m * NPB + PB_CY + g * 128 + c16 + 8);
            const unsigned yy[8] = {y0.x, y0.y, y0.z, y0.w, y1.x, y1.y, y1.z, y1.w};
            unsigned oo[8];
#pragma unroll
            for (int e = 0; e < 8; ++e) { const float ya = bf2f((unsigned short)(yy[e] & 0xffffu)), yb = bf2f((unsigned short)(yy[e] >> 16));
                oo[e] = pk2(US[t * LRU_LD + c16 + 2 * e] * gelu_tanh(ya), US[t * LRU_LD + c16 + 2 * e + 1] * gelu_tanh(yb)); }
            v4u o0, o1; o0.x = oo[0]; o0.y = oo[1]; o0.z = oo[2]; o0.w = oo[3]; o1.x = oo[4]; o1.y = oo[5]; o1.z = oo[6]; o1.w = oo[7];
            *(GAS v4u*)(MIX + m * D + 1536 + g * 128 + c16) = o0; *(GAS v4u*)(MIX + m * D + 1536 + g * 128 + c16 + 8) = o1;
        }
    }
}
__device__ __forceinline__ void lru_carry_phase(const Frame& F, const float* __restrict__ CAR_A, const float* __restrict__ CAR_H, float* __restrict__ CIN) {
    const int id = F.bx * NTHREADS + F.tid;
    if (id < 2 * BATCH * 512) {
        const int s = id >> 11, b = (id >> 9) & 3, ch = id & 511;
        float h = 0.f;
        for (int st = 0; st < 32; ++st) { const int n = s ? 31 - st : st; const size_t ci = ((size_t)((s * BATCH + b) * 32 + n)) * 512 + ch;
            CIN[ci] = h; h = CAR_A[ci] * h + CAR_H[ci]; }
    }
}
#define WA_LOAD(colbase, u_) do { const int b_ = (u_) >> 7, hkv_ = (((u_) >> 4) & 7) >> 2, q0_ = ((u_) & 15) * 128; \
    _Pragma("unroll") for (int i_ = 0; i_ < 12; ++i_) { const int ch_ = tid + NTHREADS * i_, r_ = ch_ >> 4, col_ = ch_ & 15; int j_ = q0_ - 128 + r_; j_ = j_ < 0 ? 0 : (j_ > SEQ - 1 ? SEQ - 1 : j_); \
        kreg[i_] = *(const GAS v4u*)(PB + (size_t)(b_ * SEQ + j_) * NPB + (colbase) + hkv_ * 128 + col_ * 8); } } while (0)
#define WA_STORE() do { _Pragma("unroll") for (int i_ = 0; i_ < 12; ++i_) { const int ch_ = tid + NTHREADS * i_, r_ = ch_ >> 4, col_ = ch_ & 15; \
        *(LAS v4u*)(KS + r_ * 272 + col_ * 16) = kreg[i_]; } } while (0)
__device__ __forceinline__ void wattn_phase(const Frame& F, const bf16* __restrict__ PB, const float* __restrict__ rel_bias, const float* __restrict__ sink, bf16* __restrict__ MIX) {
    LAS unsigned char* KS = F.lds;
    LAS float* btab = (LAS float*)(F.lds + 384 * 272);
    const int lane = F.lane, g = lane >> 4, c = lane & 15, w = F.wave, tid = F.tid;
    constexpr int NUNITS = BATCH * 8 * (SEQ / 128);
    v4u kreg[12];
    int unit = F.bx, bias_hq = -1;
    if (unit < NUNITS) WA_LOAD(O_AK, unit);
    while (unit < NUNITS) {
        const int b = unit >> 7, hq = (unit >> 4) & 7, qb = unit & 15;
        const int q0 = qb * 128;
        __syncthreads();
        WA_STORE();
        if (hq != bias_hq) { if (tid < 304) { const int rel = tid - 143; btab[tid] = (rel >= -128 && rel <= 128) ? rel_bias[t5_bucket(rel) * 8 + hq] : -1e30f; } bias_hq = hq; }
        __syncthreads();
        WA_LOAD(O_AV, unit);
        f32x4 S[17];
#pragma unroll
        for (int kt = 0; kt < 17; ++kt) S[kt] = (f32x4){0.f, 0.f, 0.f, 0.f};
        const bf16* qrow = PB + (size_t)(b * SEQ + q0 + 16 * w + c) * NPB + O_AQ + hq * 128 + g * 8;
#pragma unroll
        for (int ks = 0; ks < 4; ++ks) {
            const bf16x8 qf = *(const GAS bf16x8*)(qrow + ks * 32);
#pragma unroll
            for (int kt = 0; kt < 17; ++kt) { const bf16x8 kf = *(const LAS bf16x8*)(KS + (16 * w + 16 * kt + c) * 272 + ks * 64 + g * 16); S[kt] = __builtin_amdgcn_mfma_f32_16x16x32_bf16(kf, qf, S[kt], 0, 0, 0);
                if (kt == 8 || kt == 16) __builtin_amdgcn_sched_barrier(0); }
        }
        const float snk = sink[hq];
        float mx = snk;
        const int row_lo = (qb == 0) ? 128 : 0, row_n = ((qb == SEQ / 128 - 1) ? 256 : 384) - row_lo;
#pragma unroll
        for (int kt = 0; kt < 17; ++kt)
#pragma unroll
            for (int r = 0; r < 4; ++r) {
                const int row = 16 * w + 16 * kt + 4 * g + r;
                const float bias = btab[(4 * g - c + 15) + 16 * kt + r];
                const float s = ((unsigned)(row - row_lo) < (unsigned)row_n) ? S[kt][r] * 0.08838834764831845f + bias : -1e30f;
                S[kt][r] = s; mx = fmaxf(mx, s);
                if (r == 3 && (kt & 1)) __builtin_amdgcn_sched_barrier(0);
            }
        mx = fmaxf(mx, __shfl_xor(mx, 16)); mx = fmaxf(mx, __shfl_xor(mx, 32));
        float sum = 0.f;
#pragma unroll
        for (int kt = 0; kt < 17; ++kt)
#pragma unroll
            for (int r = 0; r < 4; ++r) { const float p = __builtin_amdgcn_exp2f((S[kt][r] - mx) * 1.4426950408889634f); S[kt][r] = p; sum += p; }
        sum += __shfl_xor(sum, 16); sum += __shfl_xor(sum, 32);
        sum += __builtin_amdgcn_exp2f((snk - mx) * 1.4426950408889634f);
        const float inv = 1.f / sum;
        bf16x8 pf[9];
#pragma unroll
        for (int s = 0; s < 9; ++s) { v4u t; t.x = pk2(S[2 * s][0] * inv, S[2 * s][1] * inv); t.y = pk2(S[2 * s][2] * inv, S[2 * s][3] * inv);
            if (s < 8) { t.z = pk2(S[2 * s + 1][0] * inv, S[2 * s + 1][1] * inv); t.w = pk2(S[2 * s + 1][2] * inv, S[2 * s + 1][3] * inv); } else { t.z = 0u; t.w = 0u; }
            pf[s] = __builtin_bit_cast(bf16x8, t); }
        __syncthreads();
        WA_STORE();
        __syncthreads();
        const int nxt = unit + F.G;
        if (nxt < NUNITS) WA_LOAD(O_AK, nxt);
        for (int dt = 0; dt < 8; ++dt) {
            f32x4 acc = {0.f, 0.f, 0.f, 0.f};
#pragma unroll
            for (int s = 0; s < 9; ++s) {
                LAS unsigned char* vp = KS + (16 * w + 32 * s + 4 * g + (c >> 2)) * 272 + (16 * dt + 4 * (c & 3)) * 2;
                const s16x4 lo = __builtin_amdgcn_ds_read_tr16_b64_v4i16((LAS s16x4*)vp);
                const s16x4 hi = __builtin_amdgcn_ds_read_tr16_b64_v4i16((LAS s16x4*)(vp + (s < 8 ? 16 * 272 : 0)));
                const bf16x8 vf = __builtin_shufflevector(lo, hi, 0, 1, 2, 3, 4, 5, 6, 7);
                acc = __builtin_amdgcn_mfma_f32_16x16x32_bf16(vf, pf[s], acc, 0, 0, 0);
            }
            v2u o; o.x = pk2(acc[0], acc[1]); o.y = pk2(acc[2], acc[3]);
            *(GAS v2u*)(MIX + (size_t)(b * SEQ + q0 + 16 * w + c) * D + hq * 128 + dt * 16 + 4 * g) = o;
        }
        unit = nxt;
    }
}
#undef WA_LOAD
#undef WA_STORE
#define XA_LOAD(u_, st_) do { const int b_ = (u_) >> 6, h_ = ((u_) >> 4) & 3; \
    if ((st_) < 4) { _Pragma("unroll") for (int i_ = 0; i_ < 8; ++i_) { const int row_ = (tid >> 4) + 32 * i_, col_ = tid & 15; \
            R[i_] = *(const GAS v4u*)(KX + (size_t)(b_ * MEM_LEN + row_) * D + h_ * 512 + (st_) * 128 + col_ * 8); } } \
    else { _Pragma("unroll") for (int i_ = 0; i_ < 8; ++i_) { const int row_ = (tid >> 5) + 16 * i_, col_ = tid & 31; \
            R[i_] = *(const GAS v4u*)(VT + (size_t)(h_ * 512 + ((st_) - 4) * 128 + row_) * MM + b_ * MEM_LEN + col_ * 8); } } } while (0)
#define XA_STORE(st_) do { if ((st_) < 4) { _Pragma("unroll") for (int i_ = 0; i_ < 8; ++i_) { const int row_ = (tid >> 4) + 32 * i_, col_ = tid & 15; *(LAS v4u*)(KS + row_ * 272 + col_ * 16) = R[i_]; } } \
    else { _Pragma("unroll") for (int i_ = 0; i_ < 8; ++i_) { const int row_ = (tid >> 5) + 16 * i_, col_ = tid & 31; *(LAS v4u*)(KS + row_ * 528 + col_ * 16) = R[i_]; } } } while (0)
__device__ __forceinline__ void xattn_phase(const Frame& F, const bf16* __restrict__ Q, const bf16* __restrict__ KX, const bf16* __restrict__ VT, bf16* __restrict__ O) {
    LAS unsigned char* KS = F.lds;
    const int lane = F.lane, g = lane >> 4, c = lane & 15, w = F.wave, tid = F.tid;
    constexpr int NUNITS = BATCH * 4 * (SEQ / 128);
    v4u R[8];
    int unit = F.bx;
    if (unit < NUNITS) XA_LOAD(unit, 0);
    while (unit < NUNITS) {
        const int b = unit >> 6, h = (unit >> 4) & 3, qb = unit & 15;
        const int m0 = b * SEQ + qb * 128 + w * 16;
        const int nxt = unit + F.G;
        f32x4 S[16];
#pragma unroll
        for (int kt = 0; kt < 16; ++kt) S[kt] = (f32x4){0.f, 0.f, 0.f, 0.f};
        const bf16* qrow = Q + (size_t)(m0 + c) * D + h * 512 + g * 8;
#pragma unroll
        for (int dc = 0; dc < 4; ++dc) {
            bf16x8 qf[4];
#pragma unroll
            for (int ks = 0; ks < 4; ++ks) qf[ks] = *(const GAS bf16x8*)(qrow + dc * 128 + ks * 32);
            __syncthreads();
            XA_STORE(dc);
            __syncthreads();
            XA_LOAD(unit, dc + 1);
#pragma unroll
            for (int ks = 0; ks < 4; ++ks) {
#pragma unroll
                for (int kt = 0; kt < 16; ++kt) { const bf16x8 kf = *(const LAS bf16x8*)(KS + (16 * kt + c) * 272 + ks * 64 + g * 16); S[kt] = __builtin_amdgcn_mfma_f32_16x16x32_bf16(kf, qf[ks], S[kt], 0, 0, 0); }
            }
        }
        float mx = -3.0e38f;
#pragma unroll
        for (int kt = 0; kt < 16; ++kt)
#pragma unroll
            for (int r = 0; r < 4; ++r) mx = fmaxf(mx, S[kt][r]);
        mx = fmaxf(mx, __shfl_xor(mx, 16)); mx = fmaxf(mx, __shfl_xor(mx, 32));
        const float sc2 = 0.044194173824159216f * 1.4426950408889634f;
        float sum = 0.f;
#pragma unroll
        for (int kt = 0; kt < 16; ++kt)
#pragma unroll
            for (int r = 0; r < 4; ++r) { const float p = __builtin_amdgcn_exp2f((S[kt][r] - mx) * sc2); S[kt][r] = p; sum += p; }
        sum += __shfl_xor(sum, 16); sum += __shfl_xor(sum, 32);
        const float inv = 1.f / sum;
        bf16x8 pf[8];
#pragma unroll
        for (int s = 0; s < 8; ++s) { v4u t; t.x = pk2(S[2 * s][0] * inv, S[2 * s][1] * inv); t.y = pk2(S[2 * s][2] * inv, S[2 * s][3] * inv); t.z = pk2(S[2 * s + 1][0] * inv, S[2 * s + 1][1] * inv); t.w = pk2(S[2 * s + 1][2] * inv, S[2 * s + 1][3] * inv);
            pf[s] = __builtin_bit_cast(bf16x8, t); }
#pragma unroll
        for (int dc = 0; dc < 4; ++dc) {
            __syncthreads();
            XA_STORE(4 + dc);
            __syncthreads();
            if (dc < 3) XA_LOAD(unit, 5 + dc); else if (nxt < NUNITS) XA_LOAD(nxt, 0);
            for (int dt = 0; dt < 8; ++dt) {
                f32x4 acc = {0.f, 0.f, 0.f, 0.f};
#pragma unroll
                for (int s = 0; s < 8; ++s) {
                    const LAS unsigned char* vp = KS + (16 * dt + c) * 528 + 64 * s + 8 * g;
                    const v2u lo = *(const LAS v2u*)vp, hi = *(const LAS v2u*)(vp + 32);
                    v4u t; t.x = lo.x; t.y = lo.y; t.z = hi.x; t.w = hi.y;
                    acc = __builtin_amdgcn_mfma_f32_16x16x32_bf16(__builtin_bit_cast(bf16x8, t), pf[s], acc, 0, 0, 0);
                }
                v2u o; o.x = pk2(acc[0], acc[1]); o.y = pk2(acc[2], acc[3]);
                *(GAS v2u*)(O + (size_t)(m0 + c) * D + h * 512 + dc * 128 + dt * 16 + 4 * g) = o;
            }
        }
        unit = nxt;
    }
}
#undef XA_LOAD
#undef XA_STORE
constexpr int NPL = 15;
enum Phase { PH_CONV = 0, PH_KV, PH_IN, PH_X1, PH_X2, PH_X3, PH_OUT, PH_RN1, PH_Q, PH_XA, PH_O, PH_RN2, PH_UP, PH_DOWN, PH_RN3 };
#define CAS __attribute__((address_space(4)))
struct Args { const float* in[31]; float* out; unsigned char* ws; int ph_lo, ph_hi, li, pad; };

__global__ void __launch_bounds__(NTHREADS, 2) fwd(Args args) {
    extern __shared__ __attribute__((aligned(16))) unsigned char lds[];
    Frame F;
    F.lds = (LAS unsigned char*)lds;
    const int wave_s = __builtin_amdgcn_readfirstlane(threadIdx.x >> 6);
    F.tid = threadIdx.x; F.lane = F.tid & 63; F.wave = wave_s;
    F.G = gridDim.x; F.bx = blockIdx.x;
    unsigned char* ws_top = args.ws;
    const int lo = args.ph_lo, hi = args.ph_hi;
    for (int u = F.tid; u < (LDS_BYTES - LDSCTL_OFF) / 4; u += NTHREADS) ((LAS unsigned*)(F.lds + LDSCTL_OFF))[u] = 0u;
    __syncthreads();
    XcdBarrier bar; bar.bar = (unsigned*)(ws_top + WS_CTL) + CW_BAR; bar.x = 0; bar.st = nullptr;
    const bool one_launch = (hi - lo) > 1;
    if (one_launch) bar = xcd_barrier_post((unsigned*)(ws_top + WS_CTL) + CW_BAR, (volatile LAS unsigned*)(F.lds + MISC_OFF) + 8);
#define SEAM(k) do { if (one_launch && (k) + 1 < hi) { xcd_barrier(bar); if (PROBE_REP & 512) xcd_barrier(bar); } } while (0)
#define IN(k) (lo <= (k) && (k) < hi)
#define REPS(bit) (1 + ((PROBE_REP >> (bit)) & 1))
#define PHASE_BEGIN() const CAS Args* ka_ = (const CAS Args*)__builtin_amdgcn_kernarg_segment_ptr(); asm volatile("" : "+s"(ka_)); \
    unsigned mk_ = ~0u; int l = l_it; asm volatile("" : "+s"(mk_), "+s"(l));     \
    int tz_ = (wave_s << 6) + (int)__builtin_amdgcn_mbcnt_hi(mk_, __builtin_amdgcn_mbcnt_lo(mk_, 0u)); asm volatile("" : "+v"(tz_)); F.tid = tz_; F.lane = tz_ & 63; F.wave = __builtin_amdgcn_readfirstlane(tz_ >> 6); \
    unsigned char* ws = ka_->ws; float* X = ka_->out; bf16* XN = (bf16*)(ws + WS_XN); bf16* Y = (bf16*)(ws + WS_Y); float* RS = (float*)(ws + WS_MISC + MISC_RS); unsigned char* wl = ws + WS_W + (size_t)(l % NWL) * WL_BYTES; \
    const int gw = F.bx * NWAVES + F.wave; (void)gw; (void)X; (void)XN; (void)Y; (void)wl; (void)RS
    const int NGW = F.G * NWAVES;

    for (int l_it = 0; l_it < DEPTH; ++l_it) {
        const int pb = l_it * NPL;
        for (int rep_ = 0; rep_ < REPS(0); ++rep_) if (IN(pb + PH_CONV)) { PHASE_BEGIN();
            LAS float* scr = (LAS float*)(F.lds + RING_OFF + F.wave * 16384);
            const int lc0 = (NWL == 1) ? l : (l == 0 ? 0 : DEPTH), lc1 = (NWL == 1) ? l + 1 : DEPTH;
            for (int lc = lc0; lc < lc1; ++lc) {
                unsigned char* wb = ws + WS_W + (size_t)(lc % NWL) * WL_BYTES;
                const ConvSeg segs[10] = {
                    {ka_->in[3] + (size_t)lc * D * DIN, D, DIN, 0, 3072, (bf16*)(wb + WL_IN), 0, ka_->in[24] + (size_t)lc * D},
                    {ka_->in[3] + (size_t)lc * D * DIN, D, DIN, 3072, 32, (bf16*)(wb + WL_Z), 0, ka_->in[24] + (size_t)lc * D},
                    {ka_->in[3] + (size_t)lc * D * DIN, D, DIN, 3104, 1024, (bf16*)(wb + WL_IN), 3072, ka_->in[24] + (size_t)lc * D},
                    {ka_->in[4] + (size_t)lc * D * D, D, D, 0, D, (bf16*)(wb + WL_OUT), 0, nullptr},
                    {ka_->in[18] + (size_t)lc * D * D, D, D, 0, D, (bf16*)(wb + WL_XQ), 0, ka_->in[27] + (size_t)lc * D},
                    {ka_->in[19] + (size_t)lc * D * D, D, D, 0, D, (bf16*)(wb + WL_XK), 0, nullptr},
                    {ka_->in[20] + (size_t)lc * D * D, D, D, 0, D, (bf16*)(wb + WL_XV), 0, nullptr},
                    {ka_->in[21] + (size_t)lc * D * D, D, D, 0, D, (bf16*)(wb + WL_XO), 0, nullptr},
                    {ka_->in[22] + (size_t)lc * D * DFF, D, DFF, 0, DFF, (bf16*)(wb + WL_UP), 0, ka_->in[29] + (size_t)lc * D},
                    {ka_->in[23] + (size_t)lc * DFF * D, DFF, D, 0, D, (bf16*)(wb + WL_DOWN), 0, nullptr}};
                int total = 0;
#pragma unroll
                for (int s = 0; s < 10; ++s) total += seg_items(segs[s]);
                for (int it = gw; it < total; it += NGW) {
                    int r = it;
#pragma unroll
                    for (int s = 0; s < 10; ++s) { const int n = seg_items(segs[s]);
                        if (r >= 0 && r < n) p0_transpose_item(segs[s].W, segs[s].K, segs[s].N, segs[s].c0, segs[s].WT, segs[s].r0, segs[s].ncols / 32, segs[s].gain, scr, r, F.lane);
                        r -= n; }
                }
            }
            for (int lc = lc0; lc < lc1; ++lc) {
                bf16* lg = (bf16*)(ws + WS_W + (size_t)(lc % NWL) * WL_BYTES + WL_LRUG);
                for (int it = gw; it < 16 * 8; it += NGW) { const int mi = it >> 3, gate = mi >> 3, s = (mi >> 2) & 1, gg = mi & 3;
                    p0_transpose_item(ka_->in[gate ? 15 : 13] + ((size_t)lc * 8 + s * 4 + gg) * 16384, 128, 128, 0, lg + (size_t)((s * 2 + gate) * 4 + gg) * 16384, 0, 4, nullptr, scr, it & 7, F.lane); }
            }
            if (l == 0) for (int m = gw; m < M; m += NGW) init_row(F.lane, ka_->in[0] + (size_t)m * D, XN + (size_t)m * D, RS + m);
            for (int lc = lc0; lc < lc1; ++lc)
                for (int m = gw; m < MM; m += NGW) norm_row(F.lane, ka_->in[1] + (size_t)m * D, ka_->in[26] + (size_t)lc * D, (bf16*)(ws + WS_MEMN) + ((size_t)lc * MM + m) * D, nullptr);
        }
        if (l_it == 0 || NWL == 1) SEAM(pb + PH_CONV);
        for (int rep_ = 0; rep_ < REPS(1); ++rep_) if (IN(pb + PH_KV)) { PHASE_BEGIN();
            const int lc0 = (NWL == 1) ? l : (l == 0 ? 0 : DEPTH), lc1 = (NWL == 1) ? l + 1 : DEPTH;
            if (lc1 > lc0) {
                const bf16* base = (const bf16*)(ws + WS_W);
                pg8::Gemm g{base, base, 0, 0, D};
                pg8::KvOrder S; S.G = F.G; S.c = F.bx; S.NL = lc1 - lc0; S.l0 = lc0;
                S.memn_p0 = (int)((WS_MEMN - WS_W) / MiB) + 4 * lc0; S.memn_ps = 4;
                S.xk_p0 = (int)(((size_t)(lc0 % NWL) * WL_BYTES + WL_XK) / MiB); S.xv_p0 = (int)(((size_t)(lc0 % NWL) * WL_BYTES + WL_XV) / MiB); S.w_ps = (int)(WL_BYTES / MiB);
                pg8::EpiBf16<0> E{(bf16*)(ws + WS_KX), D, (bf16*)(ws + WS_VT), MM, nullptr};
                pg8::gemm_phase<pg8::EpiBf16<0>, pg8::KvOrder, true, true>(F.lds + RING_OFF, g, S, E, F.tid);
            }
        }
        if (l_it == 0 || NWL == 1) SEAM(pb + PH_KV);
        for (int rep_ = 0; rep_ < REPS(2); ++rep_) if (IN(pb + PH_IN)) { PHASE_BEGIN();
            pg8::Gemm g{XN, (const bf16*)(wl + WL_IN), M, NPB, D}; pg8::StaticOrder S; S.init(M, NPB, F.G, F.bx);
            pg8::EpiBf16<0> E{(bf16*)(ws + WS_PB), NPB, nullptr, 0, RS};
            pg8::gemm_phase<pg8::EpiBf16<0>, pg8::StaticOrder, true, true>(F.lds + RING_OFF, g, S, E, F.tid);
            zgemm(F, XN, (const bf16*)(wl + WL_Z), RS, (float*)(ws + WS_Z));
        }
        SEAM(pb + PH_IN);
        if (IN(pb + PH_X1)) { PHASE_BEGIN();
            for (int rep_ = 0; rep_ < REPS(3); ++rep_) gla_u_phase(F, (const bf16*)(ws + WS_PB), (const float*)(ws + WS_Z), ka_->in[6] + (size_t)l * 4096, ka_->in[7] + (size_t)l * 256, ka_->in[8] + (size_t)l * 4096, ka_->in[9] + (size_t)l * 256,
                        (float*)(ws + WS_GLAU), (float*)(ws + WS_MISC + MISC_DEC));
            for (int rep_ = 0; rep_ < REPS(5); ++rep_) lru_phase<false>(F, (const bf16*)(ws + WS_PB), (const bf16*)(wl + WL_LRUG), ka_->in[11] + (size_t)l * 2048, ka_->in[12] + (size_t)l * 512, ka_->in[14] + (size_t)l * 1024, ka_->in[16] + (size_t)l * 1024, ka_->in[17] + (size_t)l * 1024,
                             (float*)(ws + WS_MISC + MISC_CAR_A), (float*)(ws + WS_MISC + MISC_CAR_H), nullptr, nullptr); }
        SEAM(pb + PH_X1);
        if (IN(pb + PH_X2)) { PHASE_BEGIN();
            gla_state_phase(F, (float*)(ws + WS_GLAU), (const float*)(ws + WS_MISC + MISC_DEC));
            lru_carry_phase(F, (const float*)(ws + WS_MISC + MISC_CAR_A), (const float*)(ws + WS_MISC + MISC_CAR_H), (float*)(ws + WS_MISC + MISC_CIN));
            for (int rep_ = 0; rep_ < REPS(6); ++rep_) wattn_phase(F, (const bf16*)(ws + WS_PB), ka_->in[2], ka_->in[5] + l * 8, (bf16*)(ws + WS_MIX)); }
        SEAM(pb + PH_X2);
        if (IN(pb + PH_X3)) { PHASE_BEGIN();
            for (int rep_ = 0; rep_ < REPS(7); ++rep_) gla_o_phase(F, (const bf16*)(ws + WS_PB), (const float*)(ws + WS_Z), ka_->in[6] + (size_t)l * 4096, ka_->in[7] + (size_t)l * 256, ka_->in[8] + (size_t)l * 4096, ka_->in[9] + (size_t)l * 256,
                        (const float*)(ws + WS_GLAU), ka_->in[10] + (size_t)l * 512, (bf16*)(ws + WS_MIX));
            for (int rep_ = 0; rep_ < REPS(8); ++rep_) lru_phase<true>(F, (const bf16*)(ws + WS_PB), (const bf16*)(wl + WL_LRUG), ka_->in[11] + (size_t)l * 2048, ka_->in[12] + (size_t)l * 512, ka_->in[14] + (size_t)l * 1024, ka_->in[16] + (size_t)l * 1024, ka_->in[17] + (size_t)l * 1024,
                            nullptr, nullptr, (const float*)(ws + WS_MISC + MISC_CIN), (bf16*)(ws + WS_MIX)); }
        SEAM(pb + PH_X3);
        for (int rep_ = 0; rep_ < REPS(2); ++rep_) if (IN(pb + PH_OUT)) { PHASE_BEGIN();
            pg8::Gemm g{(const bf16*)(ws + WS_MIX), (const bf16*)(wl + WL_OUT), M, D, D}; pg8::StaticOrder S; S.init(M, D, F.G, F.bx);
            pg8::EpiBf16<0> E{Y, D, nullptr, 0, nullptr};
            pg8::gemm_phase<pg8::EpiBf16<0>, pg8::StaticOrder, true, true>(F.lds + RING_OFF, g, S, E, F.tid);
        }
        SEAM(pb + PH_OUT);
        if (IN(pb + PH_RN1)) { PHASE_BEGIN(); if (NGW * 4 == M) resid_rows<4>(F.lane, XN + (size_t)gw * D, Y + (size_t)gw * D, (size_t)NGW * D, ka_->in[25] + (size_t)l * D, RS + gw, (size_t)NGW, nullptr); else for (int m = gw; m < M; m += NGW) resid_row(F.lane, XN + (size_t)m * D, Y + (size_t)m * D, ka_->in[25] + (size_t)l * D, RS + m, nullptr); }
        SEAM(pb + PH_RN1);
        for (int rep_ = 0; rep_ < REPS(2); ++rep_) if (IN(pb + PH_Q)) { PHASE_BEGIN();
            pg8::Gemm g{XN, (const bf16*)(wl + WL_XQ), M, D, D}; pg8::StaticOrder S; S.init(M, D, F.G, F.bx);
            pg8::EpiBf16<0> E{(bf16*)(ws + WS_Q), D, nullptr, 0, RS};
            pg8::gemm_phase<pg8::EpiBf16<0>, pg8::StaticOrder, true, true>(F.lds + RING_OFF, g, S, E, F.tid);
        }
        SEAM(pb + PH_Q);
        for (int rep_ = 0; rep_ < REPS(4); ++rep_) if (IN(pb + PH_XA)) { PHASE_BEGIN(); xattn_phase(F, (const bf16*)(ws + WS_Q), (const bf16*)(ws + WS_KX) + (size_t)l * MM * D, (const bf16*)(ws + WS_VT) + (size_t)l * D * MM, (bf16*)(ws + WS_O)); }
        SEAM(pb + PH_XA);
        for (int rep_ = 0; rep_ < REPS(2); ++rep_) if (IN(pb + PH_O)) { PHASE_BEGIN();
            pg8::Gemm g{(const bf16*)(ws + WS_O), (const bf16*)(wl + WL_XO), M, D, D}; pg8::StaticOrder S; S.init(M, D, F.G, F.bx);
            pg8::EpiBf16<0> E{Y, D, nullptr, 0, nullptr};
            pg8::gemm_phase<pg8::EpiBf16<0>, pg8::StaticOrder, true, true>(F.lds + RING_OFF, g, S, E, F.tid);
        }
        SEAM(pb + PH_O);
        if (IN(pb + PH_RN2)) { PHASE_BEGIN(); if (NGW * 4 == M) resid_rows<4>(F.lane, XN + (size_t)gw * D, Y + (size_t)gw * D, (size_t)NGW * D, ka_->in[28] + (size_t)l * D, RS + gw, (size_t)NGW, nullptr); else for (int m = gw; m < M; m += NGW) resid_row(F.lane, XN + (size_t)m * D, Y + (size_t)m * D, ka_->in[28] + (size_t)l * D, RS + m, nullptr); }
        SEAM(pb + PH_RN2);
        for (int rep_ = 0; rep_ < REPS(2); ++rep_) if (IN(pb + PH_UP)) { PHASE_BEGIN();
            pg8::Gemm g{XN, (const bf16*)(wl + WL_UP), M, DFF, D}; pg8::StaticOrder S; S.init(M, DFF, F.G, F.bx);
            pg8::EpiBf16<1> E{(bf16*)(ws + WS_H), DFF, nullptr, 0, RS};
            pg8::gemm_phase<pg8::EpiBf16<1>, pg8::StaticOrder, true, true>(F.lds + RING_OFF, g, S, E, F.tid);
        }
        SEAM(pb + PH_UP);
        for (int rep_ = 0; rep_ < REPS(2); ++rep_) if (IN(pb + PH_DOWN)) { PHASE_BEGIN();
            pg8::Gemm g{(const bf16*)(ws + WS_H), (const bf16*)(wl + WL_DOWN), M, D, DFF}; pg8::StaticOrder S; S.init(M, D, F.G, F.bx);
            pg8::EpiBf16<0> E{Y, D, nullptr, 0, nullptr};
            pg8::gemm_phase<pg8::EpiBf16<0>, pg8::StaticOrder, true, true>(F.lds + RING_OFF, g, S, E, F.tid);
        }
        SEAM(pb + PH_DOWN);
        if (IN(pb + PH_RN3)) { PHASE_BEGIN(); if (NGW * 4 == M) resid_rows<4>(F.lane, XN + (size_t)gw * D, Y + (size_t)gw * D, (size_t)NGW * D, ka_->in[30] + (size_t)l * D, RS + gw, (size_t)NGW, (l + 1 < DEPTH) ? nullptr : X + (size_t)gw * D); else for (int m = gw; m < M; m += NGW) resid_row(F.lane, XN + (size_t)m * D, Y + (size_t)m * D, ka_->in[30] + (size_t)l * D, RS + m, (l + 1 < DEPTH) ? nullptr : X + (size_t)m * D); }
        SEAM(pb + PH_RN3);
    }
#undef IN
#undef SEAM
}
extern "C" void kernel_launch(void* const* d_in, const int* in_sizes, int n_in, void* d_out, int out_size, void* d_ws, size_t ws_size, hipStream_t stream) {
    static int grid = 0;
    if (grid == 0) {
        int dev = 0, cus = 0;
        if (n_in != 31 || out_size != M * D || ws_size < WS_END) { fprintf(stderr, "kernel_launch: built for 31 inputs, %d outputs, >= %zu bytes of workspace; got %d, %d, %zu\n", M * D, (size_t)WS_END, n_in, out_size, ws_size); grid = -1; return; }
        if (hipGetDevice(&dev) != hipSuccess || hipDeviceGetAttribute(&cus, hipDeviceAttributeMultiprocessorCount, dev) != hipSuccess) { fprintf(stderr, "kernel_launch: device query failed\n"); grid = -1; return; }
        if (hipFuncSetAttribute((const void*)fwd, hipFuncAttributeMaxDynamicSharedMemorySize, LDS_BYTES) != hipSuccess) { fprintf(stderr, "kernel_launch: hipFuncSetAttribute failed\n"); grid = -1; return; }
        int per_cu = 0;
        if (hipOccupancyMaxActiveBlocksPerMultiprocessor(&per_cu, (const void*)fwd, NTHREADS, LDS_BYTES) != hipSuccess || per_cu < 1) { fprintf(stderr, "kernel_launch: occupancy query reports %d workgroups per CU\n", per_cu); (void)hipGetLastError(); }
        grid = cus;
    }
    if (grid < 0) return;
    unsigned char* ws = (unsigned char*)d_ws;
    (void)hipMemsetAsync(ws + WS_CTL, 0, CTL_ZERO_BYTES, stream);
    Args a{};
    for (int i = 0; i < 31; ++i) a.in[i] = (const float*)d_in[i];
    a.out = (float*)d_out; a.ws = ws;
#if defined(MK_PER_PHASE) && MK_PER_PHASE
    for (int p = 0; p < DEPTH * NPL; ++p) { if (NWL == 4 && p >= NPL && (p % NPL) < 2) continue; a.ph_lo = p; a.ph_hi = p + 1; hipLaunchKernelGGL(fwd, dim3(grid), dim3(NTHREADS), LDS_BYTES, stream, a); }
#else
    a.ph_lo = 0; a.ph_hi = DEPTH * NPL;
    hipLaunchKernelGGL(fwd, dim3(grid), dim3(NTHREADS), LDS_BYTES, stream, a);
    const hipError_t le = hipPeekAtLastError();
    if (le != hipSuccess) fprintf(stderr, "kernel_launch: launch failed: %s\n", hipGetErrorName(le));
#endif
}
```

Before: 4.725 ms.

## Use ds_bpermute shuffles, vectorize weight transpose loads, pad LDS strides, add probes

```diff
diff --git a/kernel.hip b/kernel.hip
--- a/kernel.hip
+++ b/kernel.hip
@@ -2,6 +2,7 @@
 #include <cstdint>
 #include <cstdio>
 
+__device__ __forceinline__ float lane_xor_f(float v, int mask, int lane) { return __builtin_bit_cast(float, __builtin_amdgcn_ds_bpermute((lane ^ mask) << 2, __builtin_bit_cast(int, v))); }
 namespace pg8 {
 #define PG8_LAS __attribute__((address_space(3)))
 typedef unsigned short bf16_t;
@@ -252,14 +253,14 @@
 __device__ __forceinline__ unsigned f2bf(float f) { unsigned u = __builtin_bit_cast(unsigned, f); return (u + 0x7fffu + ((u >> 16) & 1u)) >> 16; }
 __device__ __forceinline__ unsigned pk2(float lo, float hi) { return f2bf(lo) | (f2bf(hi) << 16); }
 __device__ __forceinline__ float bf2f(unsigned short b) { return __builtin_bit_cast(float, (unsigned)b << 16); }
-__device__ __forceinline__ float wave_sum(float v) {
-#pragma unroll
-    for (int o = 1; o < 64; o <<= 1) v += __shfl_xor(v, o);
+__device__ __forceinline__ float wave_sum(float v, int lane) {
+#pragma unroll
+    for (int o = 1; o < 64; o <<= 1) v += lane_xor_f(v, o, lane);
     return v;
 }
-__device__ __forceinline__ float wave_max(float v) {
-#pragma unroll
-    for (int o = 1; o < 64; o <<= 1) v = fmaxf(v, __shfl_xor(v, o));
+__device__ __forceinline__ float wave_max(float v, int lane) {
+#pragma unroll
+    for (int o = 1; o < 64; o <<= 1) v = fmaxf(v, lane_xor_f(v, o, lane));
     return v;
 }
 __device__ __forceinline__ float sigmoidf_(float x) { return __builtin_amdgcn_rcpf(1.f + __builtin_amdgcn_exp2f(-1.4426950408889634f * x)); }
@@ -279,13 +280,18 @@
 
 __device__ __forceinline__ void p0_transpose_item(const float* W, int K, int N, int c0, bf16* WT, int r0, int nblk, const float* gk, LAS float* scr, int item, int lane) {
     const int kb = item / nblk, nb = item % nblk, k0 = 64 * kb, n0 = 32 * nb;
-#pragma unroll 8
-    for (int i = 0; i < 32; ++i) { const int kk = 2 * i + (lane >> 5); const float gs = gk ? gk[k0 + kk] : 1.f; scr[kk * 33 + (lane & 31)] = W[(size_t)(k0 + kk) * N + c0 + n0 + (lane & 31)] * gs; }
+    const int c = lane & 7;
+    f32x4 g0 = {1.f, 1.f, 1.f, 1.f}, g1 = {1.f, 1.f, 1.f, 1.f};
+    if (gk) { g0 = *(const GAS f32x4*)(gk + k0 + 8 * c); g1 = *(const GAS f32x4*)(gk + k0 + 8 * c + 4); }
+    f32x4 wv[8];
+#pragma unroll
+    for (int i = 0; i < 8; ++i) wv[i] = *(const GAS f32x4*)(W + (size_t)(k0 + 8 * i + (lane >> 3)) * N + c0 + n0 + 4 * (lane & 7));
+#pragma unroll
+    for (int i = 0; i < 8; ++i) { LAS float* d = scr + (8 * i + (lane >> 3)) * 33 + 4 * (lane & 7); d[0] = wv[i].x; d[1] = wv[i].y; d[2] = wv[i].z; d[3] = wv[i].w; }
     LDS_WAIT(); asm volatile("" ::: "memory");
-    const int c = lane & 7;
 #pragma unroll
     for (int j = 0; j < 4; ++j) { const int n = (lane >> 3) + 8 * j; const LAS float* s = scr + (8 * c) * 33 + n;
-        v4u o; o.x = pk2(s[0 * 33], s[1 * 33]); o.y = pk2(s[2 * 33], s[3 * 33]); o.z = pk2(s[4 * 33], s[5 * 33]); o.w = pk2(s[6 * 33], s[7 * 33]);
+        v4u o; o.x = pk2(s[0 * 33] * g0.x, s[1 * 33] * g0.y); o.y = pk2(s[2 * 33] * g0.z, s[3 * 33] * g0.w); o.z = pk2(s[4 * 33] * g1.x, s[5 * 33] * g1.y); o.w = pk2(s[6 * 33] * g1.z, s[7 * 33] * g1.w);
         *(GAS v4u*)(WT + (size_t)(r0 + n0 + n) * K + k0 + 8 * c) = o; }
     LDS_WAIT(); asm volatile("" ::: "memory");
 }
@@ -297,7 +303,7 @@
     f32x4 v[8]; float s = 0.f;
 #pragma unroll
     for (int j = 0; j < 8; ++j) { v[j] = xr[64 * j]; s += (v[j].x * v[j].x + v[j].y * v[j].y) + (v[j].z * v[j].z + v[j].w * v[j].w); }
-    const float r = rsqrtf(wave_sum(s) * (1.f / D) + EPS);
+    const float r = rsqrtf(wave_sum(s, lane) * (1.f / D) + EPS);
     GAS v2u* o8 = (GAS v2u*)xn + lane;
 #pragma unroll
     for (int j = 0; j < 8; ++j) { const f32x4 gg = gr[64 * j]; v2u w; w.x = pk2(v[j].x * r * gg.x, v[j].y * r * gg.y); w.y = pk2(v[j].z * r * gg.z, v[j].w * r * gg.w); o8[64 * j] = w;
@@ -310,7 +316,7 @@
     for (int j = 0; j < 4; ++j) { const int ch = lane + 64 * j; const f32x4 a = xr[2 * ch], b = xr[2 * ch + 1];
         s += (a.x * a.x + a.y * a.y) + (a.z * a.z + a.w * a.w) + (b.x * b.x + b.y * b.y) + (b.z * b.z + b.w * b.w);
         v4u w; w.x = pk2(a.x, a.y); w.y = pk2(a.z, a.w); w.z = pk2(b.x, b.y); w.w = pk2(b.z, b.w); ob[ch] = w; }
-    s = wave_sum(s);
+    s = wave_sum(s, lane);
     if (lane == 0) *rs = rsqrtf(s * (1.f / D) + EPS);
 }
 __device__ __forceinline__ void resid_row(int lane, bf16* xb, const bf16* y, const float* g1, float* rs, float* outf) {
@@ -322,7 +328,7 @@
     for (int j = 0; j < 4; ++j) { const unsigned yy[4] = {yv[j].x, yv[j].y, yv[j].z, yv[j].w};
 #pragma unroll
         for (int e = 0; e < 4; ++e) { const float a = bf2f((unsigned short)(yy[e] & 0xffffu)), b = bf2f((unsigned short)(yy[e] >> 16)); s += a * a + b * b; } }
-    const float r = rsqrtf(wave_sum(s) * (1.f / D) + EPS);
+    const float r = rsqrtf(wave_sum(s, lane) * (1.f / D) + EPS);
     float s2 = 0.f;
 #pragma unroll
     for (int j = 0; j < 4; ++j) { const int ch = lane + 64 * j; const f32x4 ga = gr[2 * ch], gb = gr[2 * ch + 1];
@@ -336,7 +342,7 @@
             s2 += xn[2 * e] * xn[2 * e] + xn[2 * e + 1] * xn[2 * e + 1]; }
         v4u w; w.x = pk2(xn[0], xn[1]); w.y = pk2(xn[2], xn[3]); w.z = pk2(xn[4], xn[5]); w.w = pk2(xn[6], xn[7]); xr[ch] = w;
         if (outf) { GAS f32x4* of = (GAS f32x4*)outf; of[2 * ch] = (f32x4){xn[0], xn[1], xn[2], xn[3]}; of[2 * ch + 1] = (f32x4){xn[4], xn[5], xn[6], xn[7]}; } }
-    s2 = wave_sum(s2);
+    s2 = wave_sum(s2, lane);
     if (lane == 0) *rs = rsqrtf(s2 * (1.f / D) + EPS);
 }
 template <int NR>
@@ -356,7 +362,7 @@
         for (int j = 0; j < 4; ++j) { const unsigned yy[4] = {yv[i][j].x, yv[i][j].y, yv[i][j].z, yv[i][j].w};
 #pragma unroll
             for (int e = 0; e < 4; ++e) { const float a = bf2f((unsigned short)(yy[e] & 0xffffu)), b = bf2f((unsigned short)(yy[e] >> 16)); s += a * a + b * b; } }
-        const float r = rsqrtf(wave_sum(s) * (1.f / D) + EPS);
+        const float r = rsqrtf(wave_sum(s, lane) * (1.f / D) + EPS);
         float s2 = 0.f;
         GAS v4u* xr = (GAS v4u*)(xb0 + i * stride_el);
 #pragma unroll
@@ -371,7 +377,7 @@
                 s2 += xn[2 * e] * xn[2 * e] + xn[2 * e + 1] * xn[2 * e + 1]; }
             v4u w; w.x = pk2(xn[0], xn[1]); w.y = pk2(xn[2], xn[3]); w.z = pk2(xn[4], xn[5]); w.w = pk2(xn[6], xn[7]); xr[ch] = w;
             if (outf0) { GAS f32x4* of = (GAS f32x4*)(outf0 + i * stride_el); of[2 * ch] = (f32x4){xn[0], xn[1], xn[2], xn[3]}; of[2 * ch + 1] = (f32x4){xn[4], xn[5], xn[6], xn[7]}; } }
-        s2 = wave_sum(s2);
+        s2 = wave_sum(s2, lane);
         if (lane == 0) rs0[i * rs_stride] = rsqrtf(s2 * (1.f / D) + EPS);
     }
 }
@@ -458,7 +464,7 @@
     __syncthreads();
 }
 constexpr size_t MISC_DEC = 3 * MiB;
-constexpr int GL_Z = 0, GL_TF = 8192, GL_TB = 10240, GL_VI = 12288, GL_A = 29696, GL_B = 38912, GL_P = 48128, GL_SI = 57344, GL_OF = 74752;
+constexpr int GL_Z = 0, GL_TF = 8192, GL_TB = 10240, GL_VI = 12288, GL_A = 30720, GL_B = 39936, GL_P = 49152, GL_SI = 58368, GL_OF = 76800, GL_VS = 288;
 __device__ __forceinline__ bf16x8 tr_frag(LAS unsigned char* p, int stride4) {
     const s16x4 lo = __builtin_amdgcn_ds_read_tr16_b64_v4i16((LAS s16x4*)p);
     const s16x4 hi = __builtin_amdgcn_ds_read_tr16_b64_v4i16((LAS s16x4*)(p + stride4));
@@ -499,7 +505,7 @@
 __device__ __forceinline__ void gla_store_v(const Frame& F, const v4u (&vr)[2]) {
     LAS unsigned char* VI = F.lds + GL_VI;
 #pragma unroll
-    for (int i = 0; i < 2; ++i) { const int ch = F.tid + NTHREADS * i, row = ch >> 4, col = ch & 15; *(LAS v4u*)(VI + row * 272 + col * 16) = vr[i]; }
+    for (int i = 0; i < 2; ++i) { const int ch = F.tid + NTHREADS * i, row = ch >> 4, col = ch & 15; *(LAS v4u*)(VI + row * GL_VS + col * 16) = vr[i]; }
 }
 __device__ __forceinline__ void gla_u_phase(const Frame& F, const bf16* __restrict__ PB, const float* __restrict__ Z, const float* __restrict__ w2f, const float* __restrict__ b2f,
                                             const float* __restrict__ w2b, const float* __restrict__ b2b, float* __restrict__ U, float* __restrict__ DEC) {
@@ -528,7 +534,7 @@
         __syncthreads();
         bf16x8 vf[2];
 #pragma unroll
-        for (int ts = 0; ts < 2; ++ts) vf[ts] = tr_frag(VI + (32 * ts + 8 * g + (c >> 2)) * 272 + (16 * w + 4 * (c & 3)) * 2, 4 * 272);
+        for (int ts = 0; ts < 2; ++ts) vf[ts] = tr_frag(VI + (32 * ts + 8 * g + (c >> 2)) * GL_VS + (16 * w + 4 * (c & 3)) * 2, 4 * GL_VS);
 #pragma unroll
         for (int d = 0; d < 2; ++d) {
             LAS unsigned char* KS = F.lds + (d ? GL_B : GL_A);
@@ -608,7 +614,7 @@
             {   const int row = tid >> 3, c16 = (tid & 7) * 16;
                 const f32x4 s0 = sreg[d][0], s1 = sreg[d][1], s2 = sreg[d][2], s3 = sreg[d][3];
                 v4u o0, o1; o0.x = pk2(s0.x, s0.y); o0.y = pk2(s0.z, s0.w); o0.z = pk2(s1.x, s1.y); o0.w = pk2(s1.z, s1.w); o1.x = pk2(s2.x, s2.y); o1.y = pk2(s2.z, s2.w); o1.z = pk2(s3.x, s3.y); o1.w = pk2(s3.z, s3.w);
-                *(LAS v4u*)(SI + row * 272 + c16 * 2) = o0; *(LAS v4u*)(SI + row * 272 + c16 * 2 + 16) = o1; }
+                *(LAS v4u*)(SI + row * GL_VS + c16 * 2) = o0; *(LAS v4u*)(SI + row * GL_VS + c16 * 2 + 16) = o1; }
             __syncthreads();
 #pragma unroll
             for (int q2 = 0; q2 < 2; ++q2) {
@@ -624,8 +630,8 @@
             __syncthreads();
             bf16x8 vf[2], sf[2];
 #pragma unroll
-            for (int s2 = 0; s2 < 2; ++s2) { vf[s2] = tr_frag(VI + (32 * s2 + 8 * g + (c >> 2)) * 272 + (16 * w + 4 * (c & 3)) * 2, 4 * 272);
-                sf[s2] = tr_frag(SI + (32 * s2 + 8 * g + (c >> 2)) * 272 + (16 * w + 4 * (c & 3)) * 2, 4 * 272); }
+            for (int s2 = 0; s2 < 2; ++s2) { vf[s2] = tr_frag(VI + (32 * s2 + 8 * g + (c >> 2)) * GL_VS + (16 * w + 4 * (c & 3)) * 2, 4 * GL_VS);
+                sf[s2] = tr_frag(SI + (32 * s2 + 8 * g + (c >> 2)) * GL_VS + (16 * w + 4 * (c & 3)) * 2, 4 * GL_VS); }
 #pragma unroll
             for (int tt = 0; tt < 4; ++tt)
 #pragma unroll
@@ -642,7 +648,7 @@
             float o[16]; float ss = 0.f;
 #pragma unroll
             for (int e = 0; e < 16; ++e) { o[e] = OF[t * 132 + c16 + e]; ss += o[e] * o[e]; }
-            ss += __shfl_xor(ss, 1); ss += __shfl_xor(ss, 2); ss += __shfl_xor(ss, 4);
+            ss += lane_xor_f(ss, 1, lane); ss += lane_xor_f(ss, 2, lane); ss += lane_xor_f(ss, 4, lane);
             const float rs = rsqrtf(ss * (1.f / 128.f) + EPS);
             const unsigned gg[8] = {g0.x, g0.y, g0.z, g0.w, g1.x, g1.y, g1.z, g1.w};
             unsigned oo[8];
@@ -759,11 +765,11 @@
 #define WA_LOAD(colbase, u_) do { const int b_ = (u_) >> 7, hkv_ = (((u_) >> 4) & 7) >> 2, q0_ = ((u_) & 15) * 128; \
     _Pragma("unroll") for (int i_ = 0; i_ < 12; ++i_) { const int ch_ = tid + NTHREADS * i_, r_ = ch_ >> 4, col_ = ch_ & 15; int j_ = q0_ - 128 + r_; j_ = j_ < 0 ? 0 : (j_ > SEQ - 1 ? SEQ - 1 : j_); \
         kreg[i_] = *(const GAS v4u*)(PB + (size_t)(b_ * SEQ + j_) * NPB + (colbase) + hkv_ * 128 + col_ * 8); } } while (0)
-#define WA_STORE() do { _Pragma("unroll") for (int i_ = 0; i_ < 12; ++i_) { const int ch_ = tid + NTHREADS * i_, r_ = ch_ >> 4, col_ = ch_ & 15; \
-        *(LAS v4u*)(KS + r_ * 272 + col_ * 16) = kreg[i_]; } } while (0)
+#define WA_STORE(stride_) do { _Pragma("unroll") for (int i_ = 0; i_ < 12; ++i_) { const int ch_ = tid + NTHREADS * i_, r_ = ch_ >> 4, col_ = ch_ & 15; \
+        *(LAS v4u*)(KS + r_ * (stride_) + col_ * 16) = kreg[i_]; } } while (0)
 __device__ __forceinline__ void wattn_phase(const Frame& F, const bf16* __restrict__ PB, const float* __restrict__ rel_bias, const float* __restrict__ sink, bf16* __restrict__ MIX) {
     LAS unsigned char* KS = F.lds;
-    LAS float* btab = (LAS float*)(F.lds + 384 * 272);
+    LAS float* btab = (LAS float*)(F.lds + 384 * 288);
     const int lane = F.lane, g = lane >> 4, c = lane & 15, w = F.wave, tid = F.tid;
     constexpr int NUNITS = BATCH * 8 * (SEQ / 128);
     v4u kreg[12];
@@ -773,7 +779,7 @@
         const int b = unit >> 7, hq = (unit >> 4) & 7, qb = unit & 15;
         const int q0 = qb * 128;
         __syncthreads();
-        WA_STORE();
+        WA_STORE(272);
         if (hq != bias_hq) { if (tid < 304) { const int rel = tid - 143; btab[tid] = (rel >= -128 && rel <= 128) ? rel_bias[t5_bucket(rel) * 8 + hq] : -1e30f; } bias_hq = hq; }
         __syncthreads();
         WA_LOAD(O_AV, unit);
@@ -801,13 +807,13 @@
                 S[kt][r] = s; mx = fmaxf(mx, s);
                 if (r == 3 && (kt & 1)) __builtin_amdgcn_sched_barrier(0);
             }
-        mx = fmaxf(mx, __shfl_xor(mx, 16)); mx = fmaxf(mx, __shfl_xor(mx, 32));
+        mx = fmaxf(mx, lane_xor_f(mx, 16, lane)); mx = fmaxf(mx, lane_xor_f(mx, 32, lane));
         float sum = 0.f;
 #pragma unroll
         for (int kt = 0; kt < 17; ++kt)
 #pragma unroll
             for (int r = 0; r < 4; ++r) { const float p = __builtin_amdgcn_exp2f((S[kt][r] - mx) * 1.4426950408889634f); S[kt][r] = p; sum += p; }
-        sum += __shfl_xor(sum, 16); sum += __shfl_xor(sum, 32);
+        sum += lane_xor_f(sum, 16, lane); sum += lane_xor_f(sum, 32, lane);
         sum += __builtin_amdgcn_exp2f((snk - mx) * 1.4426950408889634f);
         const float inv = 1.f / sum;
         bf16x8 pf[9];
@@ -816,7 +822,7 @@
             if (s < 8) { t.z = pk2(S[2 * s + 1][0] * inv, S[2 * s + 1][1] * inv); t.w = pk2(S[2 * s + 1][2] * inv, S[2 * s + 1][3] * inv); } else { t.z = 0u; t.w = 0u; }
             pf[s] = __builtin_bit_cast(bf16x8, t); }
         __syncthreads();
-        WA_STORE();
+        WA_STORE(288);
         __syncthreads();
         const int nxt = unit + F.G;
         if (nxt < NUNITS) WA_LOAD(O_AK, nxt);
@@ -824,9 +830,9 @@
             f32x4 acc = {0.f, 0.f, 0.f, 0.f};
 #pragma unroll
             for (int s = 0; s < 9; ++s) {
-                LAS unsigned char* vp = KS + (16 * w + 32 * s + 4 * g + (c >> 2)) * 272 + (16 * dt + 4 * (c & 3)) * 2;
+                LAS unsigned char* vp = KS + (16 * w + 32 * s + 4 * g + (c >> 2)) * 288 + (16 * dt + 4 * (c & 3)) * 2;
                 const s16x4 lo = __builtin_amdgcn_ds_read_tr16_b64_v4i16((LAS s16x4*)vp);
-                const s16x4 hi = __builtin_amdgcn_ds_read_tr16_b64_v4i16((LAS s16x4*)(vp + (s < 8 ? 16 * 272 : 0)));
+                const s16x4 hi = __builtin_amdgcn_ds_read_tr16_b64_v4i16((LAS s16x4*)(vp + (s < 8 ? 16 * 288 : 0)));
                 const bf16x8 vf = __builtin_shufflevector(lo, hi, 0, 1, 2, 3, 4, 5, 6, 7);
                 acc = __builtin_amdgcn_mfma_f32_16x16x32_bf16(vf, pf[s], acc, 0, 0, 0);
             }
@@ -880,14 +886,14 @@
         for (int kt = 0; kt < 16; ++kt)
 #pragma unroll
             for (int r = 0; r < 4; ++r) mx = fmaxf(mx, S[kt][r]);
-        mx = fmaxf(mx, __shfl_xor(mx, 16)); mx = fmaxf(mx, __shfl_xor(mx, 32));
+        mx = fmaxf(mx, lane_xor_f(mx, 16, lane)); mx = fmaxf(mx, lane_xor_f(mx, 32, lane));
         const float sc2 = 0.044194173824159216f * 1.4426950408889634f;
         float sum = 0.f;
 #pragma unroll
         for (int kt = 0; kt < 16; ++kt)
 #pragma unroll
             for (int r = 0; r < 4; ++r) { const float p = __builtin_amdgcn_exp2f((S[kt][r] - mx) * sc2); S[kt][r] = p; sum += p; }
-        sum += __shfl_xor(sum, 16); sum += __shfl_xor(sum, 32);
+        sum += lane_xor_f(sum, 16, lane); sum += lane_xor_f(sum, 32, lane);
         const float inv = 1.f / sum;
         bf16x8 pf[8];
 #pragma unroll
@@ -940,11 +946,10 @@
 #define IN(k) (lo <= (k) && (k) < hi)
 #define REPS(bit) (1 + ((PROBE_REP >> (bit)) & 1))
 #define PHASE_BEGIN() const CAS Args* ka_ = (const CAS Args*)__builtin_amdgcn_kernarg_segment_ptr(); asm volatile("" : "+s"(ka_)); \
-    unsigned mk_ = ~0u; int l = l_it; asm volatile("" : "+s"(mk_), "+s"(l));     \
+    unsigned mk_ = ~0u; int l = l_it, bx_ = (int)blockIdx.x, G_ = (int)gridDim.x; asm volatile("" : "+s"(mk_), "+s"(l), "+s"(bx_), "+s"(G_)); F.bx = bx_; F.G = G_;     \
     int tz_ = (wave_s << 6) + (int)__builtin_amdgcn_mbcnt_hi(mk_, __builtin_amdgcn_mbcnt_lo(mk_, 0u)); asm volatile("" : "+v"(tz_)); F.tid = tz_; F.lane = tz_ & 63; F.wave = __builtin_amdgcn_readfirstlane(tz_ >> 6); \
     unsigned char* ws = ka_->ws; float* X = ka_->out; bf16* XN = (bf16*)(ws + WS_XN); bf16* Y = (bf16*)(ws + WS_Y); float* RS = (float*)(ws + WS_MISC + MISC_RS); unsigned char* wl = ws + WS_W + (size_t)(l % NWL) * WL_BYTES; \
-    const int gw = F.bx * NWAVES + F.wave; (void)gw; (void)X; (void)XN; (void)Y; (void)wl; (void)RS
-    const int NGW = F.G * NWAVES;
+    const int gw = F.bx * NWAVES + F.wave, NGW = F.G * NWAVES; (void)gw; (void)NGW; (void)X; (void)XN; (void)Y; (void)wl; (void)RS
 
     for (int l_it = 0; l_it < DEPTH; ++l_it) {
         const int pb = l_it * NPL;
@@ -998,7 +1003,7 @@
             }
         }
         if (l_it == 0 || NWL == 1) SEAM(pb + PH_KV);
-        for (int rep_ = 0; rep_ < REPS(2); ++rep_) if (IN(pb + PH_IN)) { PHASE_BEGIN();
+        for (int rep_ = 0; rep_ < REPS(2); ++rep_) if (IN(pb + PH_IN)) { if (rep_ > 0 && (PROBE_REP & 1024)) xcd_barrier(bar); PHASE_BEGIN();
             pg8::Gemm g{XN, (const bf16*)(wl + WL_IN), M, NPB, D}; pg8::StaticOrder S; S.init(M, NPB, F.G, F.bx);
             pg8::EpiBf16<0> E{(bf16*)(ws + WS_PB), NPB, nullptr, 0, RS};
             pg8::gemm_phase<pg8::EpiBf16<0>, pg8::StaticOrder, true, true>(F.lds + RING_OFF, g, S, E, F.tid);
@@ -1022,15 +1027,15 @@
             for (int rep_ = 0; rep_ < REPS(8); ++rep_) lru_phase<true>(F, (const bf16*)(ws + WS_PB), (const bf16*)(wl + WL_LRUG), ka_->in[11] + (size_t)l * 2048, ka_->in[12] + (size_t)l * 512, ka_->in[14] + (size_t)l * 1024, ka_->in[16] + (size_t)l * 1024, ka_->in[17] + (size_t)l * 1024,
                             nullptr, nullptr, (const float*)(ws + WS_MISC + MISC_CIN), (bf16*)(ws + WS_MIX)); }
         SEAM(pb + PH_X3);
-        for (int rep_ = 0; rep_ < REPS(2); ++rep_) if (IN(pb + PH_OUT)) { PHASE_BEGIN();
+        for (int rep_ = 0; rep_ < REPS(2); ++rep_) if (IN(pb + PH_OUT)) { if (rep_ > 0 && (PROBE_REP & 1024)) xcd_barrier(bar); PHASE_BEGIN();
             pg8::Gemm g{(const bf16*)(ws + WS_MIX), (const bf16*)(wl + WL_OUT), M, D, D}; pg8::StaticOrder S; S.init(M, D, F.G, F.bx);
             pg8::EpiBf16<0> E{Y, D, nullptr, 0, nullptr};
             pg8::gemm_phase<pg8::EpiBf16<0>, pg8::StaticOrder, true, true>(F.lds + RING_OFF, g, S, E, F.tid);
         }
         SEAM(pb + PH_OUT);
-        if (IN(pb + PH_RN1)) { PHASE_BEGIN(); if (NGW * 4 == M) resid_rows<4>(F.lane, XN + (size_t)gw * D, Y + (size_t)gw * D, (size_t)NGW * D, ka_->in[25] + (size_t)l * D, RS + gw, (size_t)NGW, nullptr); else for (int m = gw; m < M; m += NGW) resid_row(F.lane, XN + (size_t)m * D, Y + (size_t)m * D, ka_->in[25] + (size_t)l * D, RS + m, nullptr); }
+        if (IN(pb + PH_RN1)) { PHASE_BEGIN(); if (NGW * 4 == M) resid_rows<4>(F.lane, XN + (size_t)gw * D, Y + (size_t)gw * D, (size_t)NGW * D, ka_->in[25] + (size_t)l * D, RS + gw, (size_t)NGW, nullptr); else for (int m = gw; m < M; m += NGW) resid_row(F.lane, XN + (size_t)m * D, Y + (size_t)m * D, ka_->in[25] + (size_t)l * D, RS + m, nullptr);  if (PROBE_REP & 2048) resid_rows<4>(F.lane, XN + (size_t)gw * D, Y + (size_t)gw * D, (size_t)NGW * D, (const float*)(ws + WS_CTL + 512 * 1024), RS + gw, (size_t)NGW, nullptr); }
         SEAM(pb + PH_RN1);
-        for (int rep_ = 0; rep_ < REPS(2); ++rep_) if (IN(pb + PH_Q)) { PHASE_BEGIN();
+        for (int rep_ = 0; rep_ < REPS(2); ++rep_) if (IN(pb + PH_Q)) { if (rep_ > 0 && (PROBE_REP & 1024)) xcd_barrier(bar); PHASE_BEGIN();
             pg8::Gemm g{XN, (const bf16*)(wl + WL_XQ), M, D, D}; pg8::StaticOrder S; S.init(M, D, F.G, F.bx);
             pg8::EpiBf16<0> E{(bf16*)(ws + WS_Q), D, nullptr, 0, RS};
             pg8::gemm_phase<pg8::EpiBf16<0>, pg8::StaticOrder, true, true>(F.lds + RING_OFF, g, S, E, F.tid);
@@ -1038,27 +1043,27 @@
         SEAM(pb + PH_Q);
         for (int rep_ = 0; rep_ < REPS(4); ++rep_) if (IN(pb + PH_XA)) { PHASE_BEGIN(); xattn_phase(F, (const bf16*)(ws + WS_Q), (const bf16*)(ws + WS_KX) + (size_t)l * MM * D, (const bf16*)(ws + WS_VT) + (size_t)l * D * MM, (bf16*)(ws + WS_O)); }
         SEAM(pb + PH_XA);
-        for (int rep_ = 0; rep_ < REPS(2); ++rep_) if (IN(pb + PH_O)) { PHASE_BEGIN();
+        for (int rep_ = 0; rep_ < REPS(2); ++rep_) if (IN(pb + PH_O)) { if (rep_ > 0 && (PROBE_REP & 1024)) xcd_barrier(bar); PHASE_BEGIN();
             pg8::Gemm g{(const bf16*)(ws + WS_O), (const bf16*)(wl + WL_XO), M, D, D}; pg8::StaticOrder S; S.init(M, D, F.G, F.bx);
             pg8::EpiBf16<0> E{Y, D, nullptr, 0, nullptr};
             pg8::gemm_phase<pg8::EpiBf16<0>, pg8::StaticOrder, true, true>(F.lds + RING_OFF, g, S, E, F.tid);
         }
         SEAM(pb + PH_O);
-        if (IN(pb + PH_RN2)) { PHASE_BEGIN(); if (NGW * 4 == M) resid_rows<4>(F.lane, XN + (size_t)gw * D, Y + (size_t)gw * D, (size_t)NGW * D, ka_->in[28] + (size_t)l * D, RS + gw, (size_t)NGW, nullptr); else for (int m = gw; m < M; m += NGW) resid_row(F.lane, XN + (size_t)m * D, Y + (size_t)m * D, ka_->in[28] + (size_t)l * D, RS + m, nullptr); }
+        if (IN(pb + PH_RN2)) { PHASE_BEGIN(); if (NGW * 4 == M) resid_rows<4>(F.lane, XN + (size_t)gw * D, Y + (size_t)gw * D, (size_t)NGW * D, ka_->in[28] + (size_t)l * D, RS + gw, (size_t)NGW, nullptr); else for (int m = gw; m < M; m += NGW) resid_row(F.lane, XN + (size_t)m * D, Y + (size_t)m * D, ka_->in[28] + (size_t)l * D, RS + m, nullptr);  if (PROBE_REP & 2048) resid_rows<4>(F.lane, XN + (size_t)gw * D, Y + (size_t)gw * D, (size_t)NGW * D, (const float*)(ws + WS_CTL + 512 * 1024), RS + gw, (size_t)NGW, nullptr); }
         SEAM(pb + PH_RN2);
-        for (int rep_ = 0; rep_ < REPS(2); ++rep_) if (IN(pb + PH_UP)) { PHASE_BEGIN();
+        for (int rep_ = 0; rep_ < REPS(2); ++rep_) if (IN(pb + PH_UP)) { if (rep_ > 0 && (PROBE_REP & 1024)) xcd_barrier(bar); PHASE_BEGIN();
             pg8::Gemm g{XN, (const bf16*)(wl + WL_UP), M, DFF, D}; pg8::StaticOrder S; S.init(M, DFF, F.G, F.bx);
             pg8::EpiBf16<1> E{(bf16*)(ws + WS_H), DFF, nullptr, 0, RS};
             pg8::gemm_phase<pg8::EpiBf16<1>, pg8::StaticOrder, true, true>(F.lds + RING_OFF, g, S, E, F.tid);
         }
         SEAM(pb + PH_UP);
-        for (int rep_ = 0; rep_ < REPS(2); ++rep_) if (IN(pb + PH_DOWN)) { PHASE_BEGIN();
+        for (int rep_ = 0; rep_ < REPS(2); ++rep_) if (IN(pb + PH_DOWN)) { if (rep_ > 0 && (PROBE_REP & 1024)) xcd_barrier(bar); PHASE_BEGIN();
             pg8::Gemm g{(const bf16*)(ws + WS_H), (const bf16*)(wl + WL_DOWN), M, D, DFF}; pg8::StaticOrder S; S.init(M, D, F.G, F.bx);
             pg8::EpiBf16<0> E{Y, D, nullptr, 0, nullptr};
             pg8::gemm_phase<pg8::EpiBf16<0>, pg8::StaticOrder, true, true>(F.lds + RING_OFF, g, S, E, F.tid);
         }
         SEAM(pb + PH_DOWN);
-        if (IN(pb + PH_RN3)) { PHASE_BEGIN(); if (NGW * 4 == M) resid_rows<4>(F.lane, XN + (size_t)gw * D, Y + (size_t)gw * D, (size_t)NGW * D, ka_->in[30] + (size_t)l * D, RS + gw, (size_t)NGW, (l + 1 < DEPTH) ? nullptr : X + (size_t)gw * D); else for (int m = gw; m < M; m += NGW) resid_row(F.lane, XN + (size_t)m * D, Y + (size_t)m * D, ka_->in[30] + (size_t)l * D, RS + m, (l + 1 < DEPTH) ? nullptr : X + (size_t)m * D); }
+        if (IN(pb + PH_RN3)) { PHASE_BEGIN(); if (NGW * 4 == M) resid_rows<4>(F.lane, XN + (size_t)gw * D, Y + (size_t)gw * D, (size_t)NGW * D, ka_->in[30] + (size_t)l * D, RS + gw, (size_t)NGW, (l + 1 < DEPTH) ? nullptr : X + (size_t)gw * D); else for (int m = gw; m < M; m += NGW) resid_row(F.lane, XN + (size_t)m * D, Y + (size_t)m * D, ka_->in[30] + (size_t)l * D, RS + m, (l + 1 < DEPTH) ? nullptr : X + (size_t)m * D);  if (PROBE_REP & 2048) resid_rows<4>(F.lane, XN + (size_t)gw * D, Y + (size_t)gw * D, (size_t)NGW * D, (const float*)(ws + WS_CTL + 512 * 1024), RS + gw, (size_t)NGW, nullptr); }
         SEAM(pb + PH_RN3);
     }
 #undef IN
```

Measured after the change: 4.448 ms. 1.06x faster.
